# Optimization experiments

Hardware: AMD Instinct MI355X
Metric: run time of the kernel (lower is better)

## Reference

```python
"""Two-layer hybrid streaming-encoder trunk (chunk-causal, CHUNK = 64 frames).

Each layer (pre-norm, plain residual adds):
  h = RMSNorm(x); one combined input projection P = h @ W_in, columns partitioned into
    A: chunked banded softmax attention (own chunk + 8 previous chunks), clipped relative-position bias per head
    B: HGRN2 gated linear recurrence with state expansion and per-layer forget-gate lower bound (chunkwise form)
    C: multi-head latent attention (low-rank compressed q / kv, decoupled rotary key), block-causal over chunks
    G: three per-channel sigmoid gate logits (one D_MODEL-wide gate per branch)
  x += W_out( sum_n sigmoid(G_n) * (y_n @ W_br[n]) )
  x += W2 relu(W1 RMSNorm(x))^2
Final RMSNorm.
Inputs: x (BATCH, SEQ, D_MODEL) float32, positions (BATCH, SEQ) int32 absolute frame indices,
per-layer weights stacked on a leading DEPTH axis. Output: (BATCH, SEQ, D_MODEL).
"""
import jax, jax.numpy as jnp
from jax import lax

D_MODEL = 1024
BATCH = 4
SEQ = 8192
DEPTH = 2

CHUNK = 64
EPS = 1e-6

A_HEADS = 8
A_HEAD_DIM = 64
A_WIDTH = A_HEADS * A_HEAD_DIM
A_LEFT_CHUNKS = 8
A_MAX_REL = 128

B_HEADS = 8
B_KEY_DIM = 64
B_VAL_DIM = 64
B_KWIDTH = B_HEADS * B_KEY_DIM
B_VWIDTH = B_HEADS * B_VAL_DIM

C_HEADS = 8
C_Q_RANK = 256
C_KV_RANK = 128
C_NOPE = 64
C_ROPE = 32
C_V = 64
C_WIDTH = C_HEADS * C_V
C_QBLOCK = 128
ROPE_BASE = 10000.0

N_BRANCH = 3
BRANCH_WIDTH = 512
D_FF = 4 * D_MODEL

IN_SPLIT_SIZES = (A_WIDTH, A_WIDTH, A_WIDTH,
                  B_KWIDTH, B_KWIDTH, B_VWIDTH, B_VWIDTH,
                  C_Q_RANK, C_KV_RANK, C_ROPE,
                  N_BRANCH * D_MODEL)
IN_COLS = sum(IN_SPLIT_SIZES)


def rmsnorm(x, g):
    x32 = x.astype(jnp.float32)
    y = x32 * lax.rsqrt(jnp.mean(jnp.square(x32), axis=-1, keepdims=True) + EPS)
    return (y * g.astype(jnp.float32)).astype(x.dtype)


def rope(x, cos, sin):
    x1, x2 = jnp.split(x.astype(jnp.float32), 2, axis=-1)
    return jnp.concatenate([x1 * cos - x2 * sin, x2 * cos + x1 * sin], axis=-1).astype(x.dtype)


def chunked_relpos_attention(q, k, v, rel_table):
    bsz, seq, heads, dh = q.shape
    n_chunks = seq // CHUNK
    pad = A_LEFT_CHUNKS * CHUNK
    band = pad + CHUNK
    k_pad = jnp.pad(k, ((0, 0), (pad, 0), (0, 0), (0, 0)))
    v_pad = jnp.pad(v, ((0, 0), (pad, 0), (0, 0), (0, 0)))
    qi = jnp.arange(CHUNK)[:, None]
    kj = jnp.arange(band)[None, :]
    rel = jnp.clip(qi + pad - kj, -A_MAX_REL, A_MAX_REL) + A_MAX_REL
    bias = rel_table.astype(jnp.float32)[:, rel]
    q_chunks = q.reshape(bsz, n_chunks, CHUNK, heads, dh).transpose(1, 0, 2, 3, 4)
    scale = dh ** -0.5

    def one_chunk(args):
        c, q_blk = args
        k_band = lax.dynamic_slice_in_dim(k_pad, c * CHUNK, band, axis=1)
        v_band = lax.dynamic_slice_in_dim(v_pad, c * CHUNK, band, axis=1)
        s = jnp.einsum('bqhd,bkhd->bhqk', q_blk, k_band).astype(jnp.float32) * scale + bias
        valid = kj >= pad - c * CHUNK
        s = jnp.where(valid[None, None], s, -jnp.inf)
        p = jax.nn.softmax(s, axis=-1).astype(v.dtype)
        return jnp.einsum('bhqk,bkhd->bqhd', p, v_band)

    out = lax.map(one_chunk, (jnp.arange(n_chunks), q_chunks))
    return out.transpose(1, 0, 2, 3, 4).reshape(bsz, seq, heads * dh)


def hgrn2_recurrence(q, f_logit, i_val, g, lower_bound, norm_g):
    bsz, seq, _ = q.shape
    n_chunks = seq // CHUNK
    f32 = jnp.float32

    def to_chunks(t, d):
        return t.astype(f32).reshape(bsz, n_chunks, CHUNK, B_HEADS, d).transpose(1, 0, 3, 2, 4)

    z = to_chunks(f_logit, B_KEY_DIM)
    lb = lower_bound.reshape(1, B_HEADS, 1, B_KEY_DIM)
    log_f = jnp.logaddexp(jnp.log(lb), jnp.log1p(-lb) + jax.nn.log_sigmoid(z))
    k = (1.0 - lb) * jax.nn.sigmoid(-z)
    qc = jax.nn.silu(to_chunks(q, B_KEY_DIM))
    vc = to_chunks(i_val, B_VAL_DIM)
    causal = jnp.tril(jnp.ones((CHUNK, CHUNK), dtype=bool))[None, None, :, :, None]

    def step(state, blk):
        q_b, k_b, lf_b, v_b = blk
        cum = jnp.cumsum(lf_b, axis=2)
        diff = cum[:, :, :, None, :] - cum[:, :, None, :, :]
        decay = jnp.exp(jnp.where(causal, diff, -jnp.inf))
        scores = jnp.einsum('bhid,bhjd,bhijd->bhij', q_b, k_b, decay)
        o = (jnp.einsum('bhij,bhjv->bhiv', scores, v_b)
             + jnp.einsum('bhid,bhdv->bhiv', q_b * jnp.exp(cum), state))
        last = cum[:, :, -1:, :]
        state = (jnp.exp(last[:, :, 0, :])[..., None] * state
                 + jnp.einsum('bhjd,bhjv->bhdv', k_b * jnp.exp(last - cum), v_b))
        return state, o

    s0 = jnp.zeros((bsz, B_HEADS, B_KEY_DIM, B_VAL_DIM), f32)
    _, o = lax.scan(step, s0, (qc, k, log_f, vc))
    o = o.transpose(1, 0, 3, 2, 4).reshape(bsz, seq, B_HEADS, B_VAL_DIM)
    o = rmsnorm(o, norm_g) * jax.nn.silu(g.astype(f32).reshape(bsz, seq, B_HEADS, B_VAL_DIM))
    return o.reshape(bsz, seq, B_VWIDTH).astype(q.dtype)


def mla_attention(c_q, c_kv, k_rope_raw, positions, q_norm_g, kv_norm_g, w_uq, w_ukv):
    bsz, seq, _ = c_q.shape
    q = (rmsnorm(c_q, q_norm_g) @ w_uq).reshape(bsz, seq, C_HEADS, C_NOPE + C_ROPE)
    kv = (rmsnorm(c_kv, kv_norm_g) @ w_ukv).reshape(bsz, seq, C_HEADS, C_NOPE + C_V)
    q_nope, q_rope = q[..., :C_NOPE], q[..., C_NOPE:]
    k_nope, v = kv[..., :C_NOPE], kv[..., C_NOPE:]
    inv_freq = ROPE_BASE ** (-jnp.arange(0, C_ROPE, 2, dtype=jnp.float32) / C_ROPE)
    ang = positions.astype(jnp.float32)[..., None] * inv_freq
    cos, sin = jnp.cos(ang)[:, :, None, :], jnp.sin(ang)[:, :, None, :]
    q_rope = rope(q_rope, cos, sin)
    k_rope = rope(k_rope_raw[:, :, None, :], cos, sin)[:, :, 0, :]
    n_blocks = seq // C_QBLOCK

    def blocks(t):
        return t.reshape(bsz, n_blocks, C_QBLOCK, C_HEADS, t.shape[-1]).transpose(1, 0, 2, 3, 4)

    key_chunk = jnp.arange(seq) // CHUNK
    scale = (C_NOPE + C_ROPE) ** -0.5

    def one_block(args):
        blk, qn, qr = args
        s = (jnp.einsum('bqhd,bkhd->bhqk', qn, k_nope)
             + jnp.einsum('bqhr,bkr->bhqk', qr, k_rope)).astype(jnp.float32) * scale
        q_chunk = (blk * C_QBLOCK + jnp.arange(C_QBLOCK)) // CHUNK
        mask = key_chunk[None, :] <= q_chunk[:, None]
        s = jnp.where(mask[None, None], s, -jnp.inf)
        p = jax.nn.softmax(s, axis=-1).astype(v.dtype)
        return jnp.einsum('bhqk,bkhd->bqhd', p, v)

    out = lax.map(one_block, (jnp.arange(n_blocks), blocks(q_nope), blocks(q_rope)))
    return out.transpose(1, 0, 2, 3, 4).reshape(bsz, seq, C_WIDTH)


def setup_inputs(seed: int = 0) -> dict:
    key = jax.random.key(seed)
    ks = jax.random.split(key, 20)
    f32 = jnp.float32

    def nrm(k, shape, fan_in):
        return jax.random.normal(k, shape, f32) * (fan_in ** -0.5)

    def gain(k, shape):
        return 1.0 + 0.05 * jax.random.normal(k, shape, f32)

    x = jax.random.normal(ks[0], (BATCH, SEQ, D_MODEL), f32)
    offset = jax.random.randint(ks[1], (BATCH, 1), 0, 4096, dtype=jnp.int32)
    positions = offset + jnp.arange(SEQ, dtype=jnp.int32)[None, :]
    return {
        'x': x,
        'positions': positions,
        'norm_mix_g': gain(ks[2], (DEPTH, D_MODEL)),
        'w_in': nrm(ks[3], (DEPTH, D_MODEL, IN_COLS), D_MODEL),
        'rel_bias': 0.2 * jax.random.normal(ks[4], (DEPTH, A_HEADS, 2 * A_MAX_REL + 1), f32),
        'hgrn_lb_logits': jax.random.normal(ks[5], (DEPTH, B_KWIDTH), f32),
        'hgrn_norm_g': gain(ks[6], (DEPTH, B_VAL_DIM)),
        'mla_q_norm_g': gain(ks[7], (DEPTH, C_Q_RANK)),
        'mla_kv_norm_g': gain(ks[8], (DEPTH, C_KV_RANK)),
        'mla_w_uq': nrm(ks[9], (DEPTH, C_Q_RANK, C_HEADS * (C_NOPE + C_ROPE)), C_Q_RANK),
        'mla_w_ukv': nrm(ks[10], (DEPTH, C_KV_RANK, C_HEADS * (C_NOPE + C_V)), C_KV_RANK),
        'w_branch': nrm(ks[11], (DEPTH, N_BRANCH, BRANCH_WIDTH, D_MODEL), BRANCH_WIDTH),
        'w_out': nrm(ks[12], (DEPTH, D_MODEL, D_MODEL), D_MODEL),
        'norm_ffn_g': gain(ks[13], (DEPTH, D_MODEL)),
        'w_ff1': nrm(ks[14], (DEPTH, D_MODEL, D_FF), D_MODEL),
        'w_ff2': nrm(ks[15], (DEPTH, D_FF, D_MODEL), D_FF),
        'final_norm_g': gain(ks[16], (D_MODEL,)),
    }


def reference(x, positions, norm_mix_g, w_in, rel_bias, hgrn_lb_logits, hgrn_norm_g,
              mla_q_norm_g, mla_kv_norm_g, mla_w_uq, mla_w_ukv, w_branch, w_out,
              norm_ffn_g, w_ff1, w_ff2, final_norm_g):
    bsz, seq, _ = x.shape
    p_lb = jax.nn.softmax(hgrn_lb_logits.astype(jnp.float32), axis=0)
    lb_all = jnp.cumsum(p_lb, axis=0)
    lb_all = lb_all - lb_all[0:1]

    for l in range(DEPTH):
        h = rmsnorm(x, norm_mix_g[l])
        proj = h @ w_in[l]
        parts = []
        start = 0
        for size in IN_SPLIT_SIZES:
            parts.append(proj[..., start:start + size])
            start += size
        a_q, a_k, a_v, b_q, b_f, b_i, b_g, c_q, c_kv, c_kr, gate_logits = parts

        y_a = chunked_relpos_attention(
            a_q.reshape(bsz, seq, A_HEADS, A_HEAD_DIM),
            a_k.reshape(bsz, seq, A_HEADS, A_HEAD_DIM),
            a_v.reshape(bsz, seq, A_HEADS, A_HEAD_DIM),
            rel_bias[l])
        y_b = hgrn2_recurrence(b_q, b_f, b_i, b_g, lb_all[l], hgrn_norm_g[l])
        y_c = mla_attention(c_q, c_kv, c_kr, positions, mla_q_norm_g[l], mla_kv_norm_g[l],
                            mla_w_uq[l], mla_w_ukv[l])

        branches = jnp.stack([y_a.astype(h.dtype), y_b.astype(h.dtype), y_c.astype(h.dtype)], axis=2)
        up = jnp.einsum('bsnw,nwd->bsnd', branches, w_branch[l])
        gates = jax.nn.sigmoid(gate_logits.reshape(bsz, seq, N_BRANCH, D_MODEL))
        merged = jnp.sum(gates * up, axis=2)
        x = x + merged @ w_out[l]

        h2 = rmsnorm(x, norm_ffn_g[l])
        x = x + jnp.square(jax.nn.relu(h2 @ w_ff1[l])) @ w_ff2[l]

    return rmsnorm(x, final_norm_g)
```

## Files before the change

kernel.hip:

```cpp
#include <hip/hip_runtime.h>
#include <hip/hip_cooperative_groups.h>
#include <cstdio>
#include <cstdint>
namespace cg = cooperative_groups;

#define LAS __attribute__((address_space(3)))
typedef unsigned short bf16_t;
typedef short bf16x8 __attribute__((ext_vector_type(8)));
typedef float f32x4 __attribute__((ext_vector_type(4)));
typedef float f32x16 __attribute__((ext_vector_type(16)));
typedef unsigned u32x4 __attribute__((ext_vector_type(4)));
typedef unsigned u32x2 __attribute__((ext_vector_type(2)));
typedef float f32x2_t __attribute__((ext_vector_type(2)));
typedef __bf16 bf16x2_t __attribute__((ext_vector_type(2)));

__device__ __forceinline__ unsigned pk2(float lo, float hi) { f32x2_t v = {lo, hi}; bf16x2_t b = __builtin_convertvector(v, bf16x2_t); return __builtin_bit_cast(unsigned, b); }
__device__ __forceinline__ bf16_t f2bf(float f) { return (bf16_t)(pk2(f, 0.f) & 0xffffu); }
__device__ __forceinline__ float bflo(unsigned w) { return __uint_as_float(w << 16); }
__device__ __forceinline__ float bfhi(unsigned w) { return __uint_as_float(w & 0xffff0000u); }
__device__ __forceinline__ float ex2(float x) { return __builtin_amdgcn_exp2f(x); }
__device__ __forceinline__ float sigm(float x) { return __builtin_amdgcn_rcpf(1.0f + ex2(-1.4426950408889634f * x)); }
__device__ __forceinline__ int crow(int r, int hi) { return (r & 3) + 8 * (r >> 2) + 4 * hi; }
__device__ __forceinline__ float shx(float v, int mask, int lane) { return __int_as_float(__builtin_amdgcn_ds_bpermute((lane ^ mask) << 2, __float_as_int(v))); }
__device__ __forceinline__ float wave_sum(float v, int lane) {
#pragma unroll
    for (int o = 1; o < 64; o <<= 1) v += shx(v, o, lane);
    return v;
}
#define LDS_WAIT() asm volatile("s_waitcnt lgkmcnt(0)" ::: "memory")
#define MFMA32(a, b, c) __builtin_amdgcn_mfma_f32_32x32x16_bf16((a), (b), (c), 0, 0, 0)

namespace pg8 {
constexpr int BM = 256, BK = 64, HALF = 128, HTB = HALF * BK * 2, STAGE_BYTES = 8 * HTB, NXCD = 8, WGM = 8;
__host__ __device__ __forceinline__ int lds_byte(int r, int c) { const int st = (r >> 4) * 2 + (c >> 5), rr = r & 15, cc = c & 31, ob = rr * 64 + cc * 2; return st * 1024 + (ob ^ (((ob >> 9) & 1) << 5)); }
__host__ __device__ __forceinline__ void stage_rc(int b, int& R, int& C) { const int st = b / 1024, sb = b % 1024, swz = sb ^ (((sb >> 9) & 1) << 5); R = (st >> 1) * 16 + swz / 64; C = (st & 1) * 32 + (swz % 64) / 2; }
__host__ __device__ __forceinline__ int perm32(int rho) { const int n = rho >> 4, i = rho & 15; return 8 * (i >> 2) + 4 * n + (i & 3); }

struct Unit { int pm, pn, z; };
struct Gemm { const bf16_t* A; const bf16_t* Bt; int M, N, K, lda, ldb; size_t za, zb; };

struct StaticOrder {
    int nM, nN, nwg, G, c;
    __device__ void init(int M, int N, int G_, int c_) { nM = M / BM; nN = N / BM; nwg = nM * nN; G = G_; c = c_; }
    __device__ bool next(int i, Unit& u) const {
        const long L = (long)i * G + c; if (L >= nwg) return false;
        int wgid = (int)L; { const int q = nwg / NXCD, r = nwg % NXCD, xcd = wgid % NXCD, off = wgid / NXCD; wgid = (xcd < r ? xcd * (q + 1) : r * (q + 1) + (xcd - r) * q) + off; }
        const int nig = WGM * nN, gid = wgid / nig, fm = gid * WGM, gsz = (nM - fm) < WGM ? (nM - fm) : WGM;
        u.pm = fm + ((wgid % nig) % gsz); u.pn = (wgid % nig) / gsz; u.z = 0; return true;
    }
};
struct BranchOrder {
    int G, c;
    __device__ bool next(int i, Unit& u) const {
        const int p = (i / 3) * G + c; if (p >= 256) return false;
        const int xcd = p & 7, off = p >> 3; u.pm = xcd * 8 + (off >> 2); u.pn = off & 3; u.z = i % 3; return true;
    }
};

template <int ACT0, int ACT1> struct EpiSplit {
    static constexpr bool PERM = true;
    bf16_t* O0; int ld0; int nsplit; bf16_t* O1; int ld1;
    __device__ __forceinline__ void operator()(const f32x4 (&acc)[2][2][4][2], const Unit& u, int wr, int wc, int fr, int fq) const {
        const bool first = u.pn < nsplit;
        bf16_t* base = first ? O0 : O1; const int ldc = first ? ld0 : ld1; const int colt = (first ? u.pn : u.pn - nsplit) * BM;
        const int act = first ? ACT0 : ACT1;
        const int row0 = u.pm * BM + wr * 64 + fr, col0 = colt + wc * 32 + 8 * fq;
#pragma unroll
        for (int ai = 0; ai < 2; ++ai)
#pragma unroll
            for (int m = 0; m < 4; ++m) { bf16_t* rowp = base + (size_t)(row0 + ai * HALF + m * 16) * ldc + col0;
#pragma unroll
                for (int bj = 0; bj < 2; ++bj) { f32x4 v0 = acc[ai][bj][m][0], v1 = acc[ai][bj][m][1];
                    if (act == 1) {
#pragma unroll
                        for (int e = 0; e < 4; ++e) { v0[e] = sigm(v0[e]); v1[e] = sigm(v1[e]); }
                    } else if (act == 2) {
#pragma unroll
                        for (int e = 0; e < 4; ++e) { const float a = fmaxf(v0[e], 0.f), b = fmaxf(v1[e], 0.f); v0[e] = a * a; v1[e] = b * b; }
                    }
                    u32x4 w; w.x = pk2(v0[0], v0[1]); w.y = pk2(v0[2], v0[3]); w.z = pk2(v1[0], v1[1]); w.w = pk2(v1[2], v1[3]);
                    *(u32x4*)(rowp + bj * HALF) = w; } }
    }
};
struct EpiBranch {
    static constexpr bool PERM = true;
    const bf16_t* Gt; bf16_t* Mg;
    __device__ __forceinline__ void operator()(const f32x4 (&acc)[2][2][4][2], const Unit& u, int wr, int wc, int fr, int fq) const {
        const int row0 = u.pm * BM + wr * 64 + fr, col0 = u.pn * BM + wc * 32 + 8 * fq;
#pragma unroll
        for (int ai = 0; ai < 2; ++ai)
#pragma unroll
            for (int m = 0; m < 4; ++m) { const size_t row = (size_t)(row0 + ai * HALF + m * 16);
#pragma unroll
                for (int bj = 0; bj < 2; ++bj) { const f32x4 v0 = acc[ai][bj][m][0], v1 = acc[ai][bj][m][1];
                    const u32x4 g = *(const u32x4*)(Gt + row * 3072 + u.z * 1024 + col0 + bj * HALF);
                    bf16_t* mp = Mg + row * 1024 + col0 + bj * HALF;
                    u32x4 pv = (u32x4){0u, 0u, 0u, 0u}; if (u.z > 0) pv = *(const u32x4*)mp;
                    float o[8];
                    o[0] = bflo(pv.x) + bflo(g.x) * v0[0]; o[1] = bfhi(pv.x) + bfhi(g.x) * v0[1]; o[2] = bflo(pv.y) + bflo(g.y) * v0[2]; o[3] = bfhi(pv.y) + bfhi(g.y) * v0[3];
                    o[4] = bflo(pv.z) + bflo(g.z) * v1[0]; o[5] = bfhi(pv.z) + bfhi(g.z) * v1[1]; o[6] = bflo(pv.w) + bflo(g.w) * v1[2]; o[7] = bfhi(pv.w) + bfhi(g.w) * v1[3];
                    u32x4 w; w.x = pk2(o[0], o[1]); w.y = pk2(o[2], o[3]); w.z = pk2(o[4], o[5]); w.w = pk2(o[6], o[7]);
                    *(u32x4*)mp = w; } }
    }
};
struct EpiResid {
    static constexpr bool PERM = true;
    const float* base; float* out;
    __device__ __forceinline__ void operator()(const f32x4 (&acc)[2][2][4][2], const Unit& u, int wr, int wc, int fr, int fq) const {
        const int row0 = u.pm * BM + wr * 64 + fr, col0 = u.pn * BM + wc * 32 + 8 * fq;
#pragma unroll
        for (int ai = 0; ai < 2; ++ai)
#pragma unroll
            for (int m = 0; m < 4; ++m) { const size_t off = (size_t)(row0 + ai * HALF + m * 16) * 1024 + col0;
#pragma unroll
                for (int bj = 0; bj < 2; ++bj) { const f32x4 b0 = *(const f32x4*)(base + off + bj * HALF), b1 = *(const f32x4*)(base + off + bj * HALF + 4);
                    *(f32x4*)(out + off + bj * HALF) = b0 + acc[ai][bj][m][0]; *(f32x4*)(out + off + bj * HALF + 4) = b1 + acc[ai][bj][m][1]; } }
    }
};

template <class Epi, class Sched>
__device__ __forceinline__ void gemm_phase(LAS unsigned char* lds, const Gemm g, const Sched& S, const Epi& E) {
    int tid = threadIdx.x; asm volatile("" : "+v"(tid));
    const int wid = __builtin_amdgcn_readfirstlane(tid >> 6), lane = tid & 63, wr = wid >> 2, wc = wid & 3, fr = lane & 15, fq = lane >> 4;
    const int K = g.K, nt = K / BK;
    unsigned voffA[2], voffB[2];
#pragma unroll
    for (int i = 0; i < 2; ++i) { int R, C; stage_rc(tid * 16 + i * 8192, R, C); const int Rb = Epi::PERM ? ((R & ~31) + perm32(R & 31)) : R;
        voffA[i] = (unsigned)(R * g.lda + C) * 2u; voffB[i] = (unsigned)(Rb * g.ldb + C) * 2u; }
    const size_t kstep = (size_t)(BK * 2);
    const size_t hstepA = (size_t)HALF * g.lda * 2, hstepB = (size_t)HALF * g.ldb * 2;
    const size_t tstepA = 2 * hstepA, tstepB = 2 * hstepB;
    const unsigned ldsw = (unsigned)wid * 1024u;
    const int aoff = lds_byte(wr * 64 + fr, fq * 8), boff = lds_byte(wc * 32 + fr, fq * 8);
#define PG8_SA(b, h) (((b) * 2 + (h)) * HTB)
#define PG8_SB(b, h) ((4 + (b) * 2 + (h)) * HTB)
#define PG8_STAGE(bufoff, gbase, voff) do { _Pragma("unroll") for (int _i = 0; _i < 2; ++_i) \
        __builtin_amdgcn_global_load_lds((const unsigned*)((const char*)(gbase) + (voff)[_i]), (LAS unsigned*)(lds + (bufoff) + ldsw + _i * 8192), 16, 0, 0); } while (0)
#define PG8_LDA(dst, b, h) do { _Pragma("unroll") for (int m = 0; m < 4; ++m) _Pragma("unroll") for (int k = 0; k < 2; ++k) dst[m][k] = *(const LAS bf16x8*)(lds + PG8_SA(b, h) + aoff + m * 2048 + k * 1024); } while (0)
#define PG8_LDB(dst, b, h) do { _Pragma("unroll") for (int n = 0; n < 2; ++n) _Pragma("unroll") for (int k = 0; k < 2; ++k) dst[n][k] = *(const LAS bf16x8*)(lds + PG8_SB(b, h) + boff + n * 2048 + k * 1024); } while (0)
#define PG8_MMA(ai, bj, At, Bt) do { __builtin_amdgcn_s_setprio(1); _Pragma("unroll") for (int m = 0; m < 4; ++m) _Pragma("unroll") for (int n = 0; n < 2; ++n) _Pragma("unroll") for (int k = 0; k < 2; ++k) \
        acc[ai][bj][m][n] = __builtin_amdgcn_mfma_f32_16x16x32_bf16(Bt[n][k], At[m][k], acc[ai][bj][m][n], 0, 0, 0); __builtin_amdgcn_s_setprio(0); } while (0)
#define PG8_WAIT_V(n) asm volatile("s_waitcnt vmcnt(" #n ")" ::: "memory")
#define PG8_WAIT_L(n) asm volatile("s_waitcnt lgkmcnt(" #n ")" ::: "memory")
#define PG8_BAR __builtin_amdgcn_s_barrier()
#define PG8_SCHED __builtin_amdgcn_sched_barrier(0)
    Unit cur, nxt; int ui = 0;
    if (!S.next(0, cur)) return;
    f32x4 acc[2][2][4][2];
#pragma unroll
    for (int a = 0; a < 2; ++a)
#pragma unroll
        for (int b = 0; b < 2; ++b)
#pragma unroll
            for (int m = 0; m < 4; ++m)
#pragma unroll
                for (int n = 0; n < 2; ++n) acc[a][b][m][n] = (f32x4){0.f, 0.f, 0.f, 0.f};
    bf16x8 At[4][2], B0[2][2], B1[2][2];
    const char* cA = (const char*)g.A + (size_t)cur.pm * tstepA + (size_t)cur.z * g.za; const char* cB = (const char*)g.Bt + (size_t)cur.pn * tstepB + (size_t)cur.z * g.zb;
    PG8_STAGE(PG8_SB(0, 0), cB, voffB); PG8_STAGE(PG8_SB(0, 1), cB + hstepB, voffB); PG8_STAGE(PG8_SA(0, 0), cA, voffA); PG8_STAGE(PG8_SA(0, 1), cA + hstepA, voffA);
    if (wr == 1) PG8_BAR;
    PG8_WAIT_V(2); PG8_BAR;
    PG8_STAGE(PG8_SB(1, 0), cB + kstep, voffB); PG8_STAGE(PG8_SA(1, 0), cA + kstep, voffA); PG8_STAGE(PG8_SB(1, 1), cB + hstepB + kstep, voffB);
    PG8_WAIT_V(6); PG8_BAR;
    for (;;) {
        const bool has_next = S.next(ui + 1, nxt);
        const char* nA = has_next ? (const char*)g.A + (size_t)nxt.pm * tstepA + (size_t)nxt.z * g.za : cA; const char* nB = has_next ? (const char*)g.Bt + (size_t)nxt.pn * tstepB + (size_t)nxt.z * g.zb : cB;
        for (int t = 0; t < nt; t += 2) {
            const bool last = (t == nt - 2);
            const char* a1 = cA + (size_t)(t + 1) * kstep;
            const char* a2 = last ? nA : cA + (size_t)(t + 2) * kstep; const char* b2 = last ? nB : cB + (size_t)(t + 2) * kstep;
            const char* a3 = a2 + kstep; const char* b3 = b2 + kstep;
            PG8_LDB(B0, 0, 0); PG8_LDB(B1, 0, 1); PG8_SCHED; PG8_LDA(At, 0, 0); PG8_STAGE(PG8_SA(1, 1), a1 + hstepA, voffA);
            PG8_WAIT_V(8); PG8_WAIT_L(0); PG8_BAR; PG8_MMA(0, 0, At, B0); PG8_MMA(0, 1, At, B1); PG8_BAR; PG8_SCHED;
            PG8_LDA(At, 0, 1); PG8_STAGE(PG8_SB(0, 0), b2, voffB); PG8_STAGE(PG8_SB(0, 1), b2 + hstepB, voffB); PG8_STAGE(PG8_SA(0, 0), a2, voffA);
            PG8_WAIT_V(8); PG8_WAIT_L(0); PG8_BAR; PG8_MMA(1, 0, At, B0); PG8_MMA(1, 1, At, B1); PG8_BAR; PG8_SCHED;
            PG8_LDB(B0, 1, 0); PG8_LDB(B1, 1, 1); PG8_SCHED; PG8_LDA(At, 1, 0); PG8_STAGE(PG8_SA(0, 1), a2 + hstepA, voffA);
            PG8_WAIT_V(8); PG8_WAIT_L(0); PG8_BAR; PG8_MMA(0, 0, At, B0); PG8_MMA(0, 1, At, B1); PG8_BAR; PG8_SCHED;
            PG8_LDA(At, 1, 1); PG8_STAGE(PG8_SB(1, 0), b3, voffB); PG8_STAGE(PG8_SB(1, 1), b3 + hstepB, voffB); PG8_STAGE(PG8_SA(1, 0), a3, voffA);
            PG8_WAIT_V(8); PG8_WAIT_L(0); PG8_BAR; PG8_MMA(1, 0, At, B0); PG8_MMA(1, 1, At, B1); PG8_BAR; PG8_SCHED;
        }
        if (wr == 0) PG8_BAR;
        { int t2_ = threadIdx.x; asm volatile("" : "+v"(t2_)); E(acc, cur, wr, wc, t2_ & 15, (t2_ >> 4) & 3); }
        if (!has_next) break;
#pragma unroll
        for (int a = 0; a < 2; ++a)
#pragma unroll
            for (int b = 0; b < 2; ++b)
#pragma unroll
                for (int m = 0; m < 4; ++m)
#pragma unroll
                    for (int n = 0; n < 2; ++n) acc[a][b][m][n] = (f32x4){0.f, 0.f, 0.f, 0.f};
        cur = nxt; cA = nA; cB = nB; ++ui;
        if (wr == 1) PG8_BAR;
    }
    PG8_WAIT_V(0);
    PG8_BAR;
#undef PG8_SA
#undef PG8_SB
#undef PG8_STAGE
#undef PG8_LDA
#undef PG8_LDB
#undef PG8_MMA
#undef PG8_WAIT_V
#undef PG8_WAIT_L
#undef PG8_BAR
#undef PG8_SCHED
}
}

constexpr int DM = 1024, SEQ = 8192, MTOT = 32768, MH = 16384, NIN = 7168, FF = 4096;
constexpr float EPS = 1e-6f, LOG2E = 1.4426950408889634f;
constexpr int LDS_BYTES = 147456;
constexpr size_t MiB = 1u << 20;
constexpr size_t WS_CTL = 0;
constexpr size_t WS_W = 1 * MiB, W_LAYER = 36 * MiB;
constexpr size_t WO_IN = 0, WO_QK = 14 * MiB, WO_V = 15 * MiB, WO_BR = 16 * MiB, WO_OUT = 19 * MiB, WO_F1 = 21 * MiB, WO_F2 = 29 * MiB;
constexpr size_t W_LAYER_REAL = 37 * MiB;
constexpr size_t WS_XN = 80 * MiB;
constexpr size_t WS_CAT = 112 * MiB;
constexpr size_t WS_KR = 124 * MiB;
constexpr size_t WS_CS = 125 * MiB;
constexpr size_t WS_P = 144 * MiB;
constexpr size_t WS_G = 272 * MiB;
constexpr size_t WS_Q = 368 * MiB;
constexpr size_t WS_KN = 392 * MiB;
constexpr size_t WS_VT = 408 * MiB;
constexpr size_t WS_Y = 424 * MiB;
constexpr size_t WS_MG = 472 * MiB;
constexpr size_t WS_H = 144 * MiB;
static_assert(WS_W + 2 * W_LAYER_REAL <= WS_XN, "weights fit");

#define OPAQUE_TID(t) int t = threadIdx.x; asm volatile("" : "+v"(t))
__device__ __forceinline__ void norm_rows_bf16(const float* x, const float* g, bf16_t* dst, int rows, int NGW) {
    OPAQUE_TID(tid_); const int lane = tid_ & 63, gw = blockIdx.x * 8 + __builtin_amdgcn_readfirstlane(tid_ >> 6);
    for (int m = gw; m < rows; m += NGW) {
        const f32x4* xr = (const f32x4*)(x + (size_t)m * DM) + lane;
        f32x4 v[4]; float s = 0.f;
#pragma unroll
        for (int j = 0; j < 4; ++j) { v[j] = xr[64 * j]; s += (v[j].x * v[j].x + v[j].y * v[j].y) + (v[j].z * v[j].z + v[j].w * v[j].w); }
        const float r = 1.0f / sqrtf(wave_sum(s, lane) * (1.0f / DM) + EPS);
        unsigned long long* o8 = (unsigned long long*)(dst + (size_t)m * DM) + lane;
#pragma unroll
        for (int j = 0; j < 4; ++j) { const f32x4 gg = ((const f32x4*)g)[lane + 64 * j];
            o8[64 * j] = (unsigned long long)pk2(v[j].x * r * gg.x, v[j].y * r * gg.y) | ((unsigned long long)pk2(v[j].z * r * gg.z, v[j].w * r * gg.w) << 32); }
    }
}
__device__ __forceinline__ void norm_rows_f32_inplace(float* x, const float* g, int rows, int NGW) {
    OPAQUE_TID(tid_); const int lane = tid_ & 63, gw = blockIdx.x * 8 + __builtin_amdgcn_readfirstlane(tid_ >> 6);
    for (int m = gw; m < rows; m += NGW) {
        f32x4* xr = (f32x4*)(x + (size_t)m * DM) + lane;
        f32x4 v[4]; float s = 0.f;
#pragma unroll
        for (int j = 0; j < 4; ++j) { v[j] = xr[64 * j]; s += (v[j].x * v[j].x + v[j].y * v[j].y) + (v[j].z * v[j].z + v[j].w * v[j].w); }
        const float r = 1.0f / sqrtf(wave_sum(s, lane) * (1.0f / DM) + EPS);
#pragma unroll
        for (int j = 0; j < 4; ++j) { const f32x4 gg = ((const f32x4*)g)[lane + 64 * j]; xr[64 * j] = v[j] * r * gg; }
    }
}
__device__ __forceinline__ void mla_prep(const bf16_t* P, const int* pos, const float* gq, const float* gkv, bf16_t* cat, bf16_t* kr, float* cs, int NGW) {
    OPAQUE_TID(tid_); const int lane = tid_ & 63, gw = blockIdx.x * 8 + __builtin_amdgcn_readfirstlane(tid_ >> 6);
    for (int m = gw; m < MH; m += NGW) {
        const bf16_t* prow = P + (size_t)m * 4096 + 3584;
        { const u32x2 w = *(const u32x2*)(prow + 4 * lane);
          const float a = bflo(w.x), b = bfhi(w.x), c = bflo(w.y), d = bfhi(w.y);
          const float r = 1.0f / sqrtf(wave_sum((a * a + b * b) + (c * c + d * d), lane) * (1.0f / 256.0f) + EPS);
          const f32x4 gg = ((const f32x4*)gq)[lane];
          u32x2 o; o.x = pk2(a * r * gg.x, b * r * gg.y); o.y = pk2(c * r * gg.z, d * r * gg.w);
          *(u32x2*)(cat + (size_t)m * 384 + 4 * lane) = o; }
        { const unsigned w = *(const unsigned*)(prow + 256 + 2 * lane);
          const float a = bflo(w), b = bfhi(w);
          const float r = 1.0f / sqrtf(wave_sum(a * a + b * b, lane) * (1.0f / 128.0f) + EPS);
          *(unsigned*)(cat + (size_t)m * 384 + 256 + 2 * lane) = pk2(a * r * gkv[2 * lane], b * r * gkv[2 * lane + 1]); }
        if (lane < 16) {
            const float x1 = __uint_as_float((unsigned)prow[384 + lane] << 16), x2 = __uint_as_float((unsigned)prow[400 + lane] << 16);
            const float invf = exp2f(-(float)lane * 0.83048202372184059f);
            double fr = (double)pos[m] * (double)invf * 0.15915494309189535;
            fr -= rint(fr);
            const float c = __builtin_amdgcn_cosf((float)fr), s = __builtin_amdgcn_sinf((float)fr);
            cs[(size_t)m * 32 + lane] = c; cs[(size_t)m * 32 + 16 + lane] = s;
            kr[(size_t)m * 32 + lane] = f2bf(x1 * c - x2 * s); kr[(size_t)m * 32 + 16 + lane] = f2bf(x2 * c + x1 * s);
        }
    }
}

constexpr int VP = 72;
template <int ND0, int KP>
__device__ __forceinline__ void qk_tile(const LAS unsigned char* Ks, const bf16x8 (&qf)[ND0], f32x16& p0, f32x16& p1, int r32, int hi) {
#pragma unroll
    for (int r = 0; r < 16; ++r) { p0[r] = 0.f; p1[r] = 0.f; }
#pragma unroll
    for (int d0 = 0; d0 < ND0; ++d0) {
        const bf16x8 a0 = *(const LAS bf16x8*)(Ks + r32 * (KP * 2) + (16 * d0 + 8 * hi) * 2);
        const bf16x8 a1 = *(const LAS bf16x8*)(Ks + (r32 + 32) * (KP * 2) + (16 * d0 + 8 * hi) * 2);
        p0 = MFMA32(a0, qf[d0], p0); p1 = MFMA32(a1, qf[d0], p1);
    }
}
__device__ __forceinline__ void softmax_pv(f32x16& p0, f32x16& p1, f32x16 (&o)[2], float& m_run, float& l_run, const LAS unsigned char* Vts, LAS float* sc, int r32, int hi) {
    float mx = fmaxf(p0[0], p1[0]);
#pragma unroll
    for (int r = 1; r < 16; ++r) mx = fmaxf(mx, fmaxf(p0[r], p1[r]));
    mx = fmaxf(mx, shx(mx, 32, r32 + 32 * hi));
    const float mn = fmaxf(m_run, mx);
    const float alpha = ex2(m_run - mn);
    m_run = mn;
    float s = 0.f;
#pragma unroll
    for (int r = 0; r < 16; ++r) { p0[r] = ex2(p0[r] - mn); p1[r] = ex2(p1[r] - mn); s += p0[r] + p1[r]; }
    l_run = l_run * alpha + s;
    if (hi == 0) sc[r32] = alpha;
    LDS_WAIT();
#pragma unroll
    for (int g4 = 0; g4 < 4; ++g4) { const f32x4 a = *(const LAS f32x4*)(sc + 8 * g4 + 4 * hi);
#pragma unroll
        for (int e = 0; e < 4; ++e) { o[0][4 * g4 + e] *= a[e]; o[1][4 * g4 + e] *= a[e]; } }
    LDS_WAIT();
#pragma unroll
    for (int ks = 0; ks < 4; ++ks) {
        u32x4 pw;
        if (ks == 0) pw = (u32x4){pk2(p0[0], p0[1]), pk2(p0[2], p0[3]), pk2(p0[4], p0[5]), pk2(p0[6], p0[7])};
        else if (ks == 1) pw = (u32x4){pk2(p0[8], p0[9]), pk2(p0[10], p0[11]), pk2(p0[12], p0[13]), pk2(p0[14], p0[15])};
        else if (ks == 2) pw = (u32x4){pk2(p1[0], p1[1]), pk2(p1[2], p1[3]), pk2(p1[4], p1[5]), pk2(p1[6], p1[7])};
        else pw = (u32x4){pk2(p1[8], p1[9]), pk2(p1[10], p1[11]), pk2(p1[12], p1[13]), pk2(p1[14], p1[15])};
        const bf16x8 pa = __builtin_bit_cast(bf16x8, pw);
        const int kvb = 16 * (ks & 1) + 32 * (ks >> 1);
#pragma unroll
        for (int db = 0; db < 2; ++db) {
            const LAS unsigned char* vp = Vts + (32 * db + r32) * (VP * 2) + (kvb + 4 * hi) * 2;
            const u32x2 lo = *(const LAS u32x2*)vp, h2 = *(const LAS u32x2*)(vp + 16);
            const u32x4 vw = (u32x4){lo.x, lo.y, h2.x, h2.y};
            o[db] = MFMA32(pa, __builtin_bit_cast(bf16x8, vw), o[db]);
        }
    }
}
__device__ __forceinline__ void attn_finish(f32x16 (&o)[2], float l_run, bf16_t* y, size_t row0, int ldy, int col0, LAS float* sc, int r32, int hi) {
    const float lt = l_run + shx(l_run, 32, r32 + 32 * hi);
    if (hi == 0) sc[r32] = 1.0f / lt;
    LDS_WAIT();
#pragma unroll
    for (int g4 = 0; g4 < 4; ++g4) { const f32x4 a = *(const LAS f32x4*)(sc + 8 * g4 + 4 * hi);
#pragma unroll
        for (int e = 0; e < 4; ++e) { const int r = 4 * g4 + e; bf16_t* yp = y + (row0 + crow(r, hi)) * ldy + col0 + r32;
            yp[0] = f2bf(o[0][r] * a[e]); yp[32] = f2bf(o[1][r] * a[e]); } }
    LDS_WAIT();
}

__device__ __forceinline__ void mla_unit(const bf16_t* Q, const bf16_t* KN, const bf16_t* KR, const bf16_t* VT, const float* CS, bf16_t* Y, int bl, int h, int qb, LAS unsigned char* lds) {
    OPAQUE_TID(tid);
    constexpr int KP = 104, KBUF = 64 * KP * 2, VBUF = 64 * VP * 2, OFF_V = 2 * KBUF, OFF_SC = OFF_V + 2 * VBUF;
    const int lane = tid & 63, w = __builtin_amdgcn_readfirstlane(tid >> 6), r32 = lane & 31, hi = lane >> 5;
    const size_t rb = (size_t)bl * SEQ;
    LAS float* sc = (LAS float*)(lds + OFF_SC) + w * 32;
    const float QS = 0.10206207261596577f * LOG2E;
    bf16x8 qf[6];
    { const size_t qrow = rb + (size_t)qb * 256 + 32 * w + r32;
      const bf16_t* qp = Q + qrow * 768 + h * 96;
#pragma unroll
      for (int d0 = 0; d0 < 4; ++d0) { const u32x4 raw = *(const u32x4*)(qp + 16 * d0 + 8 * hi);
          u32x4 t; t.x = pk2(bflo(raw.x) * QS, bfhi(raw.x) * QS); t.y = pk2(bflo(raw.y) * QS, bfhi(raw.y) * QS); t.z = pk2(bflo(raw.z) * QS, bfhi(raw.z) * QS); t.w = pk2(bflo(raw.w) * QS, bfhi(raw.w) * QS);
          qf[d0] = __builtin_bit_cast(bf16x8, t); }
      const u32x4 r1 = *(const u32x4*)(qp + 64 + 8 * hi), r2 = *(const u32x4*)(qp + 80 + 8 * hi);
      const f32x4 c0 = *(const f32x4*)(CS + qrow * 32 + 8 * hi), c1 = *(const f32x4*)(CS + qrow * 32 + 8 * hi + 4);
      const f32x4 s0 = *(const f32x4*)(CS + qrow * 32 + 16 + 8 * hi), s1 = *(const f32x4*)(CS + qrow * 32 + 16 + 8 * hi + 4);
      const float x1[8] = {bflo(r1.x), bfhi(r1.x), bflo(r1.y), bfhi(r1.y), bflo(r1.z), bfhi(r1.z), bflo(r1.w), bfhi(r1.w)};
      const float x2[8] = {bflo(r2.x), bfhi(r2.x), bflo(r2.y), bfhi(r2.y), bflo(r2.z), bfhi(r2.z), bflo(r2.w), bfhi(r2.w)};
      const float cc[8] = {c0.x, c0.y, c0.z, c0.w, c1.x, c1.y, c1.z, c1.w}, ss[8] = {s0.x, s0.y, s0.z, s0.w, s1.x, s1.y, s1.z, s1.w};
      float o1[8], o2[8];
#pragma unroll
      for (int i = 0; i < 8; ++i) { o1[i] = (x1[i] * cc[i] - x2[i] * ss[i]) * QS; o2[i] = (x2[i] * cc[i] + x1[i] * ss[i]) * QS; }
      u32x4 t1 = (u32x4){pk2(o1[0], o1[1]), pk2(o1[2], o1[3]), pk2(o1[4], o1[5]), pk2(o1[6], o1[7])}, t2 = (u32x4){pk2(o2[0], o2[1]), pk2(o2[2], o2[3]), pk2(o2[4], o2[5]), pk2(o2[6], o2[7])};
      qf[4] = __builtin_bit_cast(bf16x8, t1); qf[5] = __builtin_bit_cast(bf16x8, t2); }
    const int T = 4 * qb + 4, tmax = 4 * qb + (w >> 1);
    const int krow = tid >> 3, kch = tid & 7;
    const int rrow = (tid & 255) >> 2, rch = tid & 3;
    const bf16_t* knp = KN + (rb + krow) * 512 + h * 64 + 8 * kch;
    const bf16_t* krp = KR + (rb + rrow) * 32 + 8 * rch;
    const bf16_t* vtp = VT + (size_t)(h * 64 + krow) * MH + rb + 8 * kch;
    u32x4 gk, gr = (u32x4){0u, 0u, 0u, 0u}, gv;
#define MLA_LOAD(t) do { gk = *(const u32x4*)(knp + (size_t)(t) * 64 * 512); if (tid < 256) gr = *(const u32x4*)(krp + (size_t)(t) * 64 * 32); gv = *(const u32x4*)(vtp + (size_t)(t) * 64); } while (0)
#define MLA_STORE(b) do { *(LAS u32x4*)(lds + (b) * KBUF + krow * (KP * 2) + kch * 16) = gk; if (tid < 256) *(LAS u32x4*)(lds + (b) * KBUF + rrow * (KP * 2) + 128 + rch * 16) = gr; \
        *(LAS u32x4*)(lds + OFF_V + (b) * VBUF + krow * (VP * 2) + kch * 16) = gv; } while (0)
    f32x16 o[2];
#pragma unroll
    for (int r = 0; r < 16; ++r) { o[0][r] = 0.f; o[1][r] = 0.f; }
    float m_run = -INFINITY, l_run = 0.f;
    MLA_LOAD(0); MLA_STORE(0);
    __syncthreads();
    for (int t = 0; t < T; ++t) {
        if (t + 1 < T) MLA_LOAD(t + 1);
        if (t <= tmax) {
            f32x16 p0, p1;
            qk_tile<6, KP>(lds + (t & 1) * KBUF, qf, p0, p1, r32, hi);
            softmax_pv(p0, p1, o, m_run, l_run, lds + OFF_V + (t & 1) * VBUF, sc, r32, hi);
        }
        if (t + 1 < T) MLA_STORE((t + 1) & 1);
        __syncthreads();
    }
#undef MLA_LOAD
#undef MLA_STORE
    attn_finish(o, l_run, Y, rb + (size_t)qb * 256 + 32 * w, 1536, 1024 + h * 64, sc, r32, hi);
    __syncthreads();
}

__device__ __forceinline__ void bandattn_unit(const bf16_t* P, const float* relb  , bf16_t* Y, int bl, int h, int grp, LAS unsigned char* lds) {
    OPAQUE_TID(tid);
    constexpr int KP = 72, KBUF = 64 * KP * 2, VBUF = 64 * VP * 2, OFF_V = 2 * KBUF, OFF_SC = OFF_V + 2 * VBUF, OFF_TB = OFF_SC + 8 * 128;
    const int lane = tid & 63, w = __builtin_amdgcn_readfirstlane(tid >> 6), r32 = lane & 31, hi = lane >> 5;
    const size_t rb = (size_t)bl * SEQ;
    LAS float* sc = (LAS float*)(lds + OFF_SC) + w * 32;
    LAS float* tb = (LAS float*)(lds + OFF_TB);
    if (tid < 257) tb[tid] = relb[tid] * LOG2E;
    const float QS = 0.125f * LOG2E;
    bf16x8 qf[4];
    { const size_t qrow = rb + (size_t)grp * 256 + 32 * w + r32;
      const bf16_t* qp = P + qrow * 4096 + h * 64;
#pragma unroll
      for (int d0 = 0; d0 < 4; ++d0) { const u32x4 raw = *(const u32x4*)(qp + 16 * d0 + 8 * hi);
          u32x4 t; t.x = pk2(bflo(raw.x) * QS, bfhi(raw.x) * QS); t.y = pk2(bflo(raw.y) * QS, bfhi(raw.y) * QS); t.z = pk2(bflo(raw.z) * QS, bfhi(raw.z) * QS); t.w = pk2(bflo(raw.w) * QS, bfhi(raw.w) * QS);
          qf[d0] = __builtin_bit_cast(bf16x8, t); } }
    const int c = 4 * grp + (w >> 1);
    const int kc0 = (4 * grp - 8) > 0 ? (4 * grp - 8) : 0, kc1 = 4 * grp + 3;
    const int krow = tid >> 3, kch = tid & 7;
    const int vkv = tid & 63, vch = tid >> 6;
    const bf16_t* kp = P + (rb + krow) * 4096 + 512 + h * 64 + 8 * kch;
    const bf16_t* vp = P + (rb + vkv) * 4096 + 1024 + h * 64 + 8 * vch;
    u32x4 gk, gv;
#define BA_LOAD(kc) do { gk = *(const u32x4*)(kp + (size_t)(kc) * 64 * 4096); gv = *(const u32x4*)(vp + (size_t)(kc) * 64 * 4096); } while (0)
#define BA_STORE(b) do { *(LAS u32x4*)(lds + (b) * KBUF + krow * (KP * 2) + kch * 16) = gk; \
        LAS bf16_t* vd = (LAS bf16_t*)(lds + OFF_V + (b) * VBUF) + (8 * vch) * VP + vkv; \
        vd[0 * VP] = (bf16_t)(gv.x & 0xffffu); vd[1 * VP] = (bf16_t)(gv.x >> 16); vd[2 * VP] = (bf16_t)(gv.y & 0xffffu); vd[3 * VP] = (bf16_t)(gv.y >> 16); \
        vd[4 * VP] = (bf16_t)(gv.z & 0xffffu); vd[5 * VP] = (bf16_t)(gv.z >> 16); vd[6 * VP] = (bf16_t)(gv.w & 0xffffu); vd[7 * VP] = (bf16_t)(gv.w >> 16); } while (0)
    f32x16 o[2];
#pragma unroll
    for (int r = 0; r < 16; ++r) { o[0][r] = 0.f; o[1][r] = 0.f; }
    float m_run = -INFINITY, l_run = 0.f;
    BA_LOAD(kc0); BA_STORE(0);
    __syncthreads();
    const int qpos = 64 * c + 32 * (w & 1) + r32;
    for (int kc = kc0, it = 0; kc <= kc1; ++kc, ++it) {
        if (kc + 1 <= kc1) BA_LOAD(kc + 1);
        if (kc >= c - 8 && kc <= c) {
            f32x16 p0, p1;
            qk_tile<4, KP>(lds + (it & 1) * KBUF, qf, p0, p1, r32, hi);
            if (c - kc >= 3) { const float bb = tb[256];
#pragma unroll
                for (int r = 0; r < 16; ++r) { p0[r] += bb; p1[r] += bb; }
            } else {
#pragma unroll
                for (int r = 0; r < 16; ++r) { const int d0 = qpos - (64 * kc + crow(r, hi));
                    int i0 = d0 < -128 ? -128 : (d0 > 128 ? 128 : d0), i1 = (d0 - 32) < -128 ? -128 : ((d0 - 32) > 128 ? 128 : (d0 - 32));
                    p0[r] += tb[i0 + 128]; p1[r] += tb[i1 + 128]; }
            }
            softmax_pv(p0, p1, o, m_run, l_run, lds + OFF_V + (it & 1) * VBUF, sc, r32, hi);
        }
        if (kc + 1 <= kc1) BA_STORE((it + 1) & 1);
        __syncthreads();
    }
#undef BA_LOAD
#undef BA_STORE
    attn_finish(o, l_run, Y, rb + (size_t)grp * 256 + 32 * w, 1536, h * 64, sc, r32, hi);
    __syncthreads();
}

__device__ __forceinline__ void hgrn_unit(const bf16_t* P, const float* lbl  , const float* ng  , bf16_t* Y, int layer, int bl, int h, LAS unsigned char* lds) {
    OPAQUE_TID(tid);
    constexpr int RP = 144;
    constexpr int O_LF = 0, O_SEG = 16384, O_QT = 18432, O_KT = 27648, O_QH = 36864, O_KH = 46080, O_VT = 55296, O_ST0 = 64512, O_ST1 = 73728, O_OB = 82944, O_DL = 100352;
    const int lane = tid & 63, w = __builtin_amdgcn_readfirstlane(tid >> 6), r32 = lane & 31, hi = lane >> 5;
    const int j = tid >> 3, c8 = tid & 7;
    const size_t rb = (size_t)bl * SEQ;
    LAS float* LF = (LAS float*)(lds + O_LF); LAS float* SEG = (LAS float*)(lds + O_SEG); LAS float* OB = (LAS float*)(lds + O_OB); LAS float* DL = (LAS float*)(lds + O_DL);
    float lbv[8], ngv[8];
#pragma unroll
    for (int i = 0; i < 8; ++i) { const int d = h * 64 + 8 * c8 + i; lbv[i] = (layer == 0) ? 0.f : sigm(lbl[512 + d] - lbl[d]); ngv[i] = ng[8 * c8 + i]; }
    for (int u = tid; u < 9216 / 4; u += 512) ((LAS unsigned*)(lds + O_ST0))[u] = 0u;
    f32x16 st;
#pragma unroll
    for (int r = 0; r < 16; ++r) st[r] = 0.f;
    const bf16_t* base = P + (rb + j) * 4096 + h * 64 + 8 * c8;
    u32x4 nq = *(const u32x4*)(base + 1536), nf = *(const u32x4*)(base + 2048), ni = *(const u32x4*)(base + 2560), ngt = *(const u32x4*)(base + 3072);
    __syncthreads();
#pragma unroll 1
    for (int c = 0; c < 128; ++c) {
        const u32x4 rq = nq, rf = nf, ri = ni, rg = ngt;
        if (c + 1 < 128) { const bf16_t* nb = base + (size_t)(c + 1) * 64 * 4096; nq = *(const u32x4*)(nb + 1536); nf = *(const u32x4*)(nb + 2048); ni = *(const u32x4*)(nb + 2560); ngt = *(const u32x4*)(nb + 3072); }
        float kk[8];
        { const float z[8] = {bflo(rf.x), bfhi(rf.x), bflo(rf.y), bfhi(rf.y), bflo(rf.z), bfhi(rf.z), bflo(rf.w), bfhi(rf.w)};
          float lf[8];
#pragma unroll
          for (int i = 0; i < 8; ++i) { const float sg = sigm(z[i]); const float f = lbv[i] + (1.0f - lbv[i]) * sg; lf[i] = fmaxf(__builtin_amdgcn_logf(f), -80.0f); kk[i] = (1.0f - lbv[i]) * (1.0f - sg); }
          *(LAS f32x4*)(LF + j * 64 + 8 * c8) = (f32x4){lf[0], lf[1], lf[2], lf[3]}; *(LAS f32x4*)(LF + j * 64 + 8 * c8 + 4) = (f32x4){lf[4], lf[5], lf[6], lf[7]}; }
        __syncthreads();
        { const int d = tid & 63, sg = tid >> 6; float v[8];
#pragma unroll
          for (int k = 0; k < 8; ++k) v[k] = LF[(8 * sg + k) * 64 + d];
#pragma unroll
          for (int k = 1; k < 8; ++k) v[k] += v[k - 1];
#pragma unroll
          for (int k = 0; k < 8; ++k) LF[(8 * sg + k) * 64 + d] = v[k];
          SEG[sg * 64 + d] = v[7]; }
        __syncthreads();
        { const int sg = j >> 3;
          float off[8], tot[8], mid[8];
#pragma unroll
          for (int i = 0; i < 8; ++i) { off[i] = 0.f; tot[i] = 0.f; mid[i] = 0.f; }
#pragma unroll
          for (int s2 = 0; s2 < 8; ++s2) { const f32x4 a = *(const LAS f32x4*)(SEG + s2 * 64 + 8 * c8), b = *(const LAS f32x4*)(SEG + s2 * 64 + 8 * c8 + 4);
              const float v8[8] = {a.x, a.y, a.z, a.w, b.x, b.y, b.z, b.w};
#pragma unroll
              for (int i = 0; i < 8; ++i) { if (s2 < sg) off[i] += v8[i]; tot[i] += v8[i]; if (s2 == 3) mid[i] = tot[i]; } }
          const f32x4 ca = *(const LAS f32x4*)(LF + j * 64 + 8 * c8), cb = *(const LAS f32x4*)(LF + j * 64 + 8 * c8 + 4);
          const float cl[8] = {ca.x, ca.y, ca.z, ca.w, cb.x, cb.y, cb.z, cb.w};
          const float qr[8] = {bflo(rq.x), bfhi(rq.x), bflo(rq.y), bfhi(rq.y), bflo(rq.z), bfhi(rq.z), bflo(rq.w), bfhi(rq.w)};
          float qt[8], kt[8], qh[8], kh[8];
#pragma unroll
          for (int i = 0; i < 8; ++i) { const float cum = cl[i] + off[i]; const float qs = qr[i] * sigm(qr[i]);
              qt[i] = qs * ex2(cum - mid[i]); kt[i] = kk[i] * ex2(mid[i] - cum); qh[i] = qs * ex2(cum); kh[i] = kk[i] * ex2(tot[i] - cum); }
          *(LAS u32x4*)(lds + O_QT + j * RP + c8 * 16) = (u32x4){pk2(qt[0], qt[1]), pk2(qt[2], qt[3]), pk2(qt[4], qt[5]), pk2(qt[6], qt[7])};
          *(LAS u32x4*)(lds + O_KT + j * RP + c8 * 16) = (u32x4){pk2(kt[0], kt[1]), pk2(kt[2], kt[3]), pk2(kt[4], kt[5]), pk2(kt[6], kt[7])};
          *(LAS u32x4*)(lds + O_QH + j * RP + c8 * 16) = (u32x4){pk2(qh[0], qh[1]), pk2(qh[2], qh[3]), pk2(qh[4], qh[5]), pk2(qh[6], qh[7])};
          LAS bf16_t* khp = (LAS bf16_t*)(lds + O_KH) + (8 * c8) * 72 + j;
          LAS bf16_t* vtp = (LAS bf16_t*)(lds + O_VT) + (8 * c8) * 72 + j;
          const unsigned vw[4] = {ri.x, ri.y, ri.z, ri.w};
#pragma unroll
          for (int i = 0; i < 8; ++i) { khp[i * 72] = f2bf(kh[i]); vtp[i * 72] = (bf16_t)((i & 1) ? (vw[i >> 1] >> 16) : (vw[i >> 1] & 0xffffu)); }
          if (j == 0) { *(LAS f32x4*)(DL + 8 * c8) = (f32x4){ex2(tot[0]), ex2(tot[1]), ex2(tot[2]), ex2(tot[3])}; *(LAS f32x4*)(DL + 8 * c8 + 4) = (f32x4){ex2(tot[4]), ex2(tot[5]), ex2(tot[6]), ex2(tot[7])}; } }
        __syncthreads();
        { const LAS unsigned char* STc = lds + ((c & 1) ? O_ST1 : O_ST0);
          LAS unsigned char* STn = lds + ((c & 1) ? O_ST0 : O_ST1);
          if (w < 4) {
              const int I = w >> 1, DV = w & 1;
              f32x16 o;
#pragma unroll
              for (int r = 0; r < 16; ++r) o[r] = 0.f;
#pragma unroll
              for (int ks = 0; ks < 4; ++ks) { const bf16x8 a = *(const LAS bf16x8*)(lds + O_QH + (32 * I + r32) * RP + (16 * ks + 8 * hi) * 2);
                  const bf16x8 b = *(const LAS bf16x8*)(STc + (32 * DV + r32) * RP + (16 * ks + 8 * hi) * 2); o = MFMA32(a, b, o); }
              for (int J = 0; J <= I; ++J) {
                  f32x16 p;
#pragma unroll
                  for (int r = 0; r < 16; ++r) p[r] = 0.f;
#pragma unroll
                  for (int ks = 0; ks < 4; ++ks) { const bf16x8 a = *(const LAS bf16x8*)(lds + O_KT + (32 * J + r32) * RP + (16 * ks + 8 * hi) * 2);
                      const bf16x8 b = *(const LAS bf16x8*)(lds + O_QT + (32 * I + r32) * RP + (16 * ks + 8 * hi) * 2); p = MFMA32(a, b, p); }
                  if (J == I) {
#pragma unroll
                      for (int r = 0; r < 16; ++r) if (crow(r, hi) > r32) p[r] = 0.f;
                  }
#pragma unroll
                  for (int k2 = 0; k2 < 2; ++k2) {
                      u32x4 pw;
                      if (k2 == 0) pw = (u32x4){pk2(p[0], p[1]), pk2(p[2], p[3]), pk2(p[4], p[5]), pk2(p[6], p[7])};
                      else pw = (u32x4){pk2(p[8], p[9]), pk2(p[10], p[11]), pk2(p[12], p[13]), pk2(p[14], p[15])};
                      const LAS unsigned char* vp = lds + O_VT + (32 * DV + r32) * RP + (32 * J + 16 * k2 + 4 * hi) * 2;
                      const u32x2 lo = *(const LAS u32x2*)vp, h2 = *(const LAS u32x2*)(vp + 16);
                      const u32x4 vw4 = (u32x4){lo.x, lo.y, h2.x, h2.y};
                      o = MFMA32(__builtin_bit_cast(bf16x8, pw), __builtin_bit_cast(bf16x8, vw4), o);
                  }
              }
#pragma unroll
              for (int r = 0; r < 16; ++r) OB[(32 * I + crow(r, hi)) * 68 + 32 * DV + r32] = o[r];
          } else {
              const int ww = w - 4, Dt = ww >> 1, DV = ww & 1;
#pragma unroll
              for (int g4 = 0; g4 < 4; ++g4) { const f32x4 dl = *(const LAS f32x4*)(DL + 32 * Dt + 8 * g4 + 4 * hi);
#pragma unroll
                  for (int e = 0; e < 4; ++e) st[4 * g4 + e] *= dl[e]; }
#pragma unroll
              for (int ks = 0; ks < 4; ++ks) { const bf16x8 a = *(const LAS bf16x8*)(lds + O_KH + (32 * Dt + r32) * RP + (16 * ks + 8 * hi) * 2);
                  const bf16x8 b = *(const LAS bf16x8*)(lds + O_VT + (32 * DV + r32) * RP + (16 * ks + 8 * hi) * 2); st = MFMA32(a, b, st); }
#pragma unroll
              for (int g4 = 0; g4 < 4; ++g4) *(LAS u32x2*)(STn + (32 * DV + r32) * RP + (32 * Dt + 8 * g4 + 4 * hi) * 2) = (u32x2){pk2(st[4 * g4], st[4 * g4 + 1]), pk2(st[4 * g4 + 2], st[4 * g4 + 3])};
          } }
        __syncthreads();
        { const f32x4 a = *(const LAS f32x4*)(OB + j * 68 + 8 * c8), b = *(const LAS f32x4*)(OB + j * 68 + 8 * c8 + 4);
          const float ov[8] = {a.x, a.y, a.z, a.w, b.x, b.y, b.z, b.w};
          float ss = 0.f;
#pragma unroll
          for (int i = 0; i < 8; ++i) ss += ov[i] * ov[i];
          ss += shx(ss, 1, lane); ss += shx(ss, 2, lane); ss += shx(ss, 4, lane);
          const float r = 1.0f / sqrtf(ss * (1.0f / 64.0f) + EPS);
          const float gr[8] = {bflo(rg.x), bfhi(rg.x), bflo(rg.y), bfhi(rg.y), bflo(rg.z), bfhi(rg.z), bflo(rg.w), bfhi(rg.w)};
          float ou[8];
#pragma unroll
          for (int i = 0; i < 8; ++i) ou[i] = ov[i] * r * ngv[i] * (gr[i] * sigm(gr[i]));
          *(u32x4*)(Y + (rb + (size_t)c * 64 + j) * 1536 + 512 + h * 64 + 8 * c8) = (u32x4){pk2(ou[0], ou[1]), pk2(ou[2], ou[3]), pk2(ou[4], ou[5]), pk2(ou[6], ou[7])}; }
    }
    __syncthreads();
}

__device__ __forceinline__ void tr_item(const float* W, int ldw, int k0, int nsrc0, bf16_t* WT, int ldt, int nrow0, LAS float* scr, int lane, bool zero) {
    if (!zero) {
#pragma unroll 8
        for (int i = 0; i < 32; ++i) { const int kk = 2 * i + (lane >> 5); scr[kk * 33 + (lane & 31)] = W[(size_t)(k0 + kk) * ldw + nsrc0 + (lane & 31)]; }
    }
    LDS_WAIT();
    const int c = lane & 7;
#pragma unroll
    for (int jj = 0; jj < 4; ++jj) { const int n = (lane >> 3) + 8 * jj; const LAS float* s = scr + (8 * c) * 33 + n;
        u32x4 o = (u32x4){0u, 0u, 0u, 0u};
        if (!zero) { o.x = pk2(s[0 * 33], s[1 * 33]); o.y = pk2(s[2 * 33], s[3 * 33]); o.z = pk2(s[4 * 33], s[5 * 33]); o.w = pk2(s[6 * 33], s[7 * 33]); }
        *(u32x4*)(WT + (size_t)(nrow0 + n) * ldt + k0 + 8 * c) = o; }
    LDS_WAIT();
}

struct Args { const float* in[17]; float* out; unsigned char* ws; };

__global__ void __launch_bounds__(512, 2) fwd_kernel(Args a) {
    extern __shared__ __attribute__((aligned(16))) unsigned char lds_raw[];
    cg::grid_group grid = cg::this_grid();
    LAS unsigned char* lds = (LAS unsigned char*)lds_raw;
    const int G = gridDim.x, NGW = G * 8;
    unsigned char* ws = a.ws;
    {
        OPAQUE_TID(tid); const int lane = tid & 63, wave = __builtin_amdgcn_readfirstlane(tid >> 6), gw = blockIdx.x * 8 + wave;
        LAS float* scr = (LAS float*)(lds + wave * 16384);
        constexpr int I_IN = 16 * 224, I_BR = 768, I_OUT = 512, I_F1 = 2048, I_F2 = 2048, I_L = I_IN + I_BR + I_OUT + I_F1 + I_F2;
        for (int it = gw; it < 2 * I_L; it += NGW) {
            const int l = it / I_L; int r = it % I_L;
            unsigned char* wl = ws + WS_W + (size_t)l * W_LAYER_REAL;
            if (r < I_IN) { const int kb = r / 224, nb = r % 224, n0 = 32 * nb; const bool zero = (n0 >= 4000 && n0 < 4096); const int ns = n0 < 4000 ? n0 : n0 - 96;
                tr_item(a.in[3] + (size_t)l * 1024 * 7072, 7072, 64 * kb, zero ? 0 : ns, (bf16_t*)(wl + WO_IN), 1024, n0, scr, lane, zero); continue; }
            r -= I_IN;
            if (r < I_BR) { const int z = r / 256, rr = r % 256, kb = rr / 32, nb = rr % 32;
                tr_item(a.in[11] + ((size_t)l * 3 + z) * 512 * 1024, 1024, 64 * kb, 32 * nb, (bf16_t*)(wl + WO_BR) + (size_t)z * 1024 * 512, 512, 32 * nb, scr, lane, false); continue; }
            r -= I_BR;
            if (r < I_OUT) { const int kb = r / 32, nb = r % 32; tr_item(a.in[12] + (size_t)l * 1024 * 1024, 1024, 64 * kb, 32 * nb, (bf16_t*)(wl + WO_OUT), 1024, 32 * nb, scr, lane, false); continue; }
            r -= I_OUT;
            if (r < I_F1) { const int kb = r / 128, nb = r % 128; tr_item(a.in[14] + (size_t)l * 1024 * 4096, 4096, 64 * kb, 32 * nb, (bf16_t*)(wl + WO_F1), 1024, 32 * nb, scr, lane, false); continue; }
            r -= I_F1;
            { const int kb = r / 32, nb = r % 32; tr_item(a.in[15] + (size_t)l * 4096 * 1024, 1024, 64 * kb, 32 * nb, (bf16_t*)(wl + WO_F2), 4096, 32 * nb, scr, lane, false); }
        }
        const int gt = blockIdx.x * 512 + tid, GT_ = G * 512;
        for (int idx = gt; idx < 2 * 86016; idx += GT_) {
            const int l = idx / 86016; int r = idx % 86016;
            unsigned char* wl = ws + WS_W + (size_t)l * W_LAYER_REAL;
            const float* wuq = a.in[9] + (size_t)l * 256 * 768; const float* wukv = a.in[10] + (size_t)l * 128 * 1024;
            float v[8]; bf16_t* dst;
            if (r < 61440) { const int n = r % 1280, kc = r / 1280; dst = (bf16_t*)(wl + WO_QK) + (size_t)n * 384 + 8 * kc;
#pragma unroll
                for (int i = 0; i < 8; ++i) { const int k = 8 * kc + i;
                    v[i] = (n < 768) ? (k < 256 ? wuq[(size_t)k * 768 + n] : 0.f) : (k >= 256 ? wukv[(size_t)(k - 256) * 1024 + ((n - 768) >> 6) * 128 + ((n - 768) & 63)] : 0.f); }
            } else { r -= 61440; const int n = r % 512, kc = r / 512; dst = (bf16_t*)(wl + WO_V) + (size_t)n * 384 + 8 * kc;
#pragma unroll
                for (int i = 0; i < 8; ++i) { const int k = 8 * kc + i; v[i] = (k >= 256) ? wukv[(size_t)(k - 256) * 1024 + (n >> 6) * 128 + 64 + (n & 63)] : 0.f; }
            }
            *(u32x4*)dst = (u32x4){pk2(v[0], v[1]), pk2(v[2], v[3]), pk2(v[4], v[5]), pk2(v[6], v[7])};
        }
    }
    grid.sync();

#pragma unroll 1
    for (int l = 0; l < 2; ++l) {
        unsigned char* wl = ws + WS_W + (size_t)l * W_LAYER_REAL;
        const bf16_t* Win_t = (const bf16_t*)(wl + WO_IN); const bf16_t* WQK_t = (const bf16_t*)(wl + WO_QK); const bf16_t* WV_t = (const bf16_t*)(wl + WO_V);
        const bf16_t* Wbr_t = (const bf16_t*)(wl + WO_BR); const bf16_t* Wout_t = (const bf16_t*)(wl + WO_OUT); const bf16_t* W1_t = (const bf16_t*)(wl + WO_F1); const bf16_t* W2_t = (const bf16_t*)(wl + WO_F2);
        const float* xin = (l == 0) ? a.in[0] : a.out;
#pragma unroll 1
        for (int hf = 0; hf < 2; ++hf) {
            const size_t R0 = (size_t)hf * MH;
            unsigned char* wsq = a.ws; asm volatile("" : "+s"(wsq));
            unsigned* ctl = (unsigned*)(wsq + WS_CTL);
            bf16_t* XN = (bf16_t*)(wsq + WS_XN); bf16_t* CAT = (bf16_t*)(wsq + WS_CAT); bf16_t* KR = (bf16_t*)(wsq + WS_KR); float* CS = (float*)(wsq + WS_CS);
            bf16_t* P = (bf16_t*)(wsq + WS_P); bf16_t* GT = (bf16_t*)(wsq + WS_G); bf16_t* Q = (bf16_t*)(wsq + WS_Q); bf16_t* KN = (bf16_t*)(wsq + WS_KN); bf16_t* VT = (bf16_t*)(wsq + WS_VT);
            bf16_t* Y = (bf16_t*)(wsq + WS_Y); bf16_t* MG = (bf16_t*)(wsq + WS_MG);
            norm_rows_bf16(xin + R0 * DM, a.in[2] + l * DM, XN, MH, NGW);
            grid.sync();
            { pg8::Gemm g{XN, Win_t, MH, NIN, DM, DM, DM, 0, 0}; pg8::StaticOrder S; S.init(MH, NIN, G, (int)blockIdx.x);
              pg8::EpiSplit<0, 1> E{P, 4096, 16, GT, 3072};
              pg8::gemm_phase(lds, g, S, E); }
            grid.sync();
            mla_prep(P, (const int*)a.in[1] + R0, a.in[7] + l * 256, a.in[8] + l * 128, CAT, KR, CS, NGW);
            grid.sync();
            { pg8::Gemm g{CAT, WQK_t, MH, 1280, 384, 384, 384, 0, 0}; pg8::StaticOrder S; S.init(MH, 1280, G, (int)blockIdx.x);
              pg8::EpiSplit<0, 0> E{Q, 768, 3, KN, 512};
              pg8::gemm_phase(lds, g, S, E); }
            { pg8::Gemm g{WV_t, CAT, 512, MH, 384, 384, 384, 0, 0}; pg8::StaticOrder S; S.init(512, MH, G, (int)blockIdx.x);
              pg8::EpiSplit<0, 0> E{VT, MH, 1 << 30, VT, MH};
              pg8::gemm_phase(lds, g, S, E); }
            grid.sync();
            {
                OPAQUE_TID(tid);
                unsigned* ctr = ctl + 64 * (l * 2 + hf);
                LAS int* slot = (LAS int*)(lds + 131072);
                for (;;) {
                    if (tid == 0) slot[0] = (int)__hip_atomic_fetch_add(ctr, 1u, __ATOMIC_RELAXED, __HIP_MEMORY_SCOPE_AGENT);
                    __syncthreads();
                    const int item = __builtin_amdgcn_readfirstlane(slot[0]);
                    __syncthreads();
                    if (item >= 16 + 512 + 512) break;
                    if (item < 16) hgrn_unit(P, a.in[5], a.in[6] + l * 64, Y, l, item >> 3, item & 7, lds);
                    else if (item < 16 + 512) { const int k = item - 16; mla_unit(Q, KN, KR, VT, CS, Y, (k & 15) >> 3, k & 7, 31 - (k >> 4), lds); }
                    else { const int k = item - 528; bandattn_unit(P, a.in[4] + ((size_t)l * 8 + (k & 7)) * 257, Y, (k & 15) >> 3, k & 7, k >> 4, lds); }
                }
            }
            grid.sync();
            { pg8::Gemm g{Y, Wbr_t, MH, 1024, 512, 1536, 512, (size_t)512 * 2, (size_t)1024 * 512 * 2}; pg8::BranchOrder S{G, (int)blockIdx.x};
              pg8::EpiBranch E{GT, MG};
              pg8::gemm_phase(lds, g, S, E); }
            grid.sync();
            { pg8::Gemm g{MG, Wout_t, MH, DM, DM, DM, DM, 0, 0}; pg8::StaticOrder S; S.init(MH, DM, G, (int)blockIdx.x);
              pg8::EpiResid E{xin + R0 * DM, a.out + R0 * DM};
              pg8::gemm_phase(lds, g, S, E); }
            grid.sync();
        }
        unsigned char* wsf = a.ws; asm volatile("" : "+s"(wsf));
        bf16_t* XN = (bf16_t*)(wsf + WS_XN); bf16_t* HB = (bf16_t*)(wsf + WS_H);
        norm_rows_bf16(a.out, a.in[13] + l * DM, XN, MTOT, NGW);
        grid.sync();
        { pg8::Gemm g{XN, W1_t, MTOT, FF, DM, DM, DM, 0, 0}; pg8::StaticOrder S; S.init(MTOT, FF, G, (int)blockIdx.x);
          pg8::EpiSplit<2, 2> E{HB, FF, 1 << 30, HB, FF};
          pg8::gemm_phase(lds, g, S, E); }
        grid.sync();
        { pg8::Gemm g{HB, W2_t, MTOT, DM, FF, FF, FF, 0, 0}; pg8::StaticOrder S; S.init(MTOT, DM, G, (int)blockIdx.x);
          pg8::EpiResid E{a.out, a.out};
          pg8::gemm_phase(lds, g, S, E); }
        grid.sync();
    }
    norm_rows_f32_inplace(a.out, a.in[16], MTOT, NGW);
}

extern "C" void kernel_launch(void* const* d_in, const int* in_sizes, int n_in, void* d_out, int out_size, void* d_ws, size_t ws_size, hipStream_t stream) {
    static int grid = 0;
    if (grid == 0) {
        int dev = 0, cus = 0, per_cu = 0;
        (void)hipGetDevice(&dev);
        (void)hipDeviceGetAttribute(&cus, hipDeviceAttributeMultiprocessorCount, dev);
        (void)hipFuncSetAttribute((const void*)fwd_kernel, hipFuncAttributeMaxDynamicSharedMemorySize, LDS_BYTES);
        (void)hipOccupancyMaxActiveBlocksPerMultiprocessor(&per_cu, (const void*)fwd_kernel, 512, LDS_BYTES);
        if (per_cu < 1) per_cu = 1;
        grid = cus * per_cu;
        if (ws_size < (size_t)504 * MiB) fprintf(stderr, "kernel_launch: workspace too small (%zu)\n", ws_size);
    }
    (void)hipMemsetAsync((char*)d_ws + WS_CTL, 0, 4096, stream);
    Args a{};
    for (int i = 0; i < 17; ++i) a.in[i] = (const float*)d_in[i];
    a.out = (float*)d_out; a.ws = (unsigned char*)d_ws;
    void* args[] = {&a};
    hipError_t e = hipLaunchCooperativeKernel((void*)fwd_kernel, dim3(grid), dim3(512), args, LDS_BYTES, stream);
    if (e != hipSuccess) fprintf(stderr, "cooperative launch failed: %s (grid %d)\n", hipGetErrorString(e), grid);
}
```

Before: 5.995 ms.

## Split HGRN recurrence into parallel intra-chunk, scan, and output phases

Replaces the per-(batch,head) sequential HGRN unit, which walked 128 chunks serially inside one block, with three phases. First, per-chunk units compute the decayed q/k, the intra-chunk output and the chunk state contributions in parallel. Then a scan across chunks over the state runs on spare blocks alongside the MLA GEMMs. Finally, parallel units apply the carried-in state and the norm/gate. This removes the long serial tail of 16 HGRN items in the dynamic attention phase, at the cost of extra global round-trips through P and a new decay buffer, plus bf16 rounding of the state. The kernel-argument access is also changed to go through a KARGS pointer, and a compile-time probe path is added.

```diff
diff --git a/kernel.hip b/kernel.hip
--- a/kernel.hip
+++ b/kernel.hip
@@ -216,6 +216,7 @@
 constexpr size_t WS_W = 1 * MiB, W_LAYER = 36 * MiB;
 constexpr size_t WO_IN = 0, WO_QK = 14 * MiB, WO_V = 15 * MiB, WO_BR = 16 * MiB, WO_OUT = 19 * MiB, WO_F1 = 21 * MiB, WO_F2 = 29 * MiB;
 constexpr size_t W_LAYER_REAL = 37 * MiB;
+constexpr size_t WS_DL = 75 * MiB;
 constexpr size_t WS_XN = 80 * MiB;
 constexpr size_t WS_CAT = 112 * MiB;
 constexpr size_t WS_KR = 124 * MiB;
@@ -461,129 +462,158 @@
     __syncthreads();
 }
 
-__device__ __forceinline__ void hgrn_unit(const bf16_t* P, const float* lbl  , const float* ng  , bf16_t* Y, int layer, int bl, int h, LAS unsigned char* lds) {
+__device__ __forceinline__ void hgrn_x_unit(bf16_t* P, const float* lbl, float* DLg, int layer, int bl, int h, int c, LAS unsigned char* lds) {
     OPAQUE_TID(tid);
     constexpr int RP = 144;
-    constexpr int O_LF = 0, O_SEG = 16384, O_QT = 18432, O_KT = 27648, O_QH = 36864, O_KH = 46080, O_VT = 55296, O_ST0 = 64512, O_ST1 = 73728, O_OB = 82944, O_DL = 100352;
+    constexpr int O_LF = 0, O_SEG = 16384, O_QT = 18432, O_KT = 27648, O_KH = 36864, O_VT = 46080;
     const int lane = tid & 63, w = __builtin_amdgcn_readfirstlane(tid >> 6), r32 = lane & 31, hi = lane >> 5;
     const int j = tid >> 3, c8 = tid & 7;
+    const size_t rb = (size_t)bl * SEQ + (size_t)c * 64;
+    LAS float* LF = (LAS float*)(lds + O_LF); LAS float* SEG = (LAS float*)(lds + O_SEG);
+    bf16_t* base = P + (rb + j) * 4096 + h * 64 + 8 * c8;
+    const u32x4 rq = *(const u32x4*)(base + 1536), rf = *(const u32x4*)(base + 2048), ri = *(const u32x4*)(base + 2560);
+    float kk[8];
+    { const float z[8] = {bflo(rf.x), bfhi(rf.x), bflo(rf.y), bfhi(rf.y), bflo(rf.z), bfhi(rf.z), bflo(rf.w), bfhi(rf.w)};
+      float lf[8];
+#pragma unroll
+      for (int i = 0; i < 8; ++i) { const int d = h * 64 + 8 * c8 + i; const float lb = (layer == 0) ? 0.f : sigm(lbl[512 + d] - lbl[d]);
+          const float sg = sigm(z[i]); const float f = lb + (1.0f - lb) * sg; lf[i] = fmaxf(__builtin_amdgcn_logf(f), -80.0f); kk[i] = (1.0f - lb) * (1.0f - sg); }
+      *(LAS f32x4*)(LF + j * 64 + 8 * c8) = (f32x4){lf[0], lf[1], lf[2], lf[3]}; *(LAS f32x4*)(LF + j * 64 + 8 * c8 + 4) = (f32x4){lf[4], lf[5], lf[6], lf[7]}; }
+    __syncthreads();
+    { const int d = tid & 63, sg = tid >> 6; float v[8];
+#pragma unroll
+      for (int k = 0; k < 8; ++k) v[k] = LF[(8 * sg + k) * 64 + d];
+#pragma unroll
+      for (int k = 1; k < 8; ++k) v[k] += v[k - 1];
+#pragma unroll
+      for (int k = 0; k < 8; ++k) LF[(8 * sg + k) * 64 + d] = v[k];
+      SEG[sg * 64 + d] = v[7]; }
+    __syncthreads();
+    { const int sg = j >> 3;
+      float off[8], tot[8], mid[8];
+#pragma unroll
+      for (int i = 0; i < 8; ++i) { off[i] = 0.f; tot[i] = 0.f; mid[i] = 0.f; }
+#pragma unroll
+      for (int s2 = 0; s2 < 8; ++s2) { const f32x4 a = *(const LAS f32x4*)(SEG + s2 * 64 + 8 * c8), b = *(const LAS f32x4*)(SEG + s2 * 64 + 8 * c8 + 4);
+          const float v8[8] = {a.x, a.y, a.z, a.w, b.x, b.y, b.z, b.w};
+#pragma unroll
+          for (int i = 0; i < 8; ++i) { if (s2 < sg) off[i] += v8[i]; tot[i] += v8[i]; if (s2 == 3) mid[i] = tot[i]; } }
+      const f32x4 ca = *(const LAS f32x4*)(LF + j * 64 + 8 * c8), cb = *(const LAS f32x4*)(LF + j * 64 + 8 * c8 + 4);
+      const float cl[8] = {ca.x, ca.y, ca.z, ca.w, cb.x, cb.y, cb.z, cb.w};
+      const float qr[8] = {bflo(rq.x), bfhi(rq.x), bflo(rq.y), bfhi(rq.y), bflo(rq.z), bfhi(rq.z), bflo(rq.w), bfhi(rq.w)};
+      float qt[8], kt[8], qh[8], kh[8];
+#pragma unroll
+      for (int i = 0; i < 8; ++i) { const float cum = cl[i] + off[i]; const float qs = qr[i] * sigm(qr[i]);
+          qt[i] = qs * ex2(cum - mid[i]); kt[i] = kk[i] * ex2(mid[i] - cum); qh[i] = qs * ex2(cum); kh[i] = kk[i] * ex2(tot[i] - cum); }
+      *(LAS u32x4*)(lds + O_QT + j * RP + c8 * 16) = (u32x4){pk2(qt[0], qt[1]), pk2(qt[2], qt[3]), pk2(qt[4], qt[5]), pk2(qt[6], qt[7])};
+      *(LAS u32x4*)(lds + O_KT + j * RP + c8 * 16) = (u32x4){pk2(kt[0], kt[1]), pk2(kt[2], kt[3]), pk2(kt[4], kt[5]), pk2(kt[6], kt[7])};
+      *(u32x4*)(base + 1536) = (u32x4){pk2(qh[0], qh[1]), pk2(qh[2], qh[3]), pk2(qh[4], qh[5]), pk2(qh[6], qh[7])};
+      LAS bf16_t* khp = (LAS bf16_t*)(lds + O_KH) + (8 * c8) * 72 + j;
+      LAS bf16_t* vtp = (LAS bf16_t*)(lds + O_VT) + (8 * c8) * 72 + j;
+      const unsigned vw[4] = {ri.x, ri.y, ri.z, ri.w};
+#pragma unroll
+      for (int i = 0; i < 8; ++i) { khp[i * 72] = f2bf(kh[i]); vtp[i * 72] = (bf16_t)((i & 1) ? (vw[i >> 1] >> 16) : (vw[i >> 1] & 0xffffu)); }
+      if (j == 0) { float* dlp = DLg + ((size_t)((bl * 8 + h) * 128 + c)) * 64 + 8 * c8;
+          *(f32x4*)dlp = (f32x4){ex2(tot[0]), ex2(tot[1]), ex2(tot[2]), ex2(tot[3])}; *(f32x4*)(dlp + 4) = (f32x4){ex2(tot[4]), ex2(tot[5]), ex2(tot[6]), ex2(tot[7])}; } }
+    __syncthreads();
+    if (w < 4) {
+        const int I = w >> 1, DV = w & 1;
+        f32x16 o;
+#pragma unroll
+        for (int r = 0; r < 16; ++r) o[r] = 0.f;
+        for (int J = 0; J <= I; ++J) {
+            f32x16 p;
+#pragma unroll
+            for (int r = 0; r < 16; ++r) p[r] = 0.f;
+#pragma unroll
+            for (int ks = 0; ks < 4; ++ks) { const bf16x8 a = *(const LAS bf16x8*)(lds + O_KT + (32 * J + r32) * RP + (16 * ks + 8 * hi) * 2);
+                const bf16x8 b = *(const LAS bf16x8*)(lds + O_QT + (32 * I + r32) * RP + (16 * ks + 8 * hi) * 2); p = MFMA32(a, b, p); }
+            if (J == I) {
+#pragma unroll
+                for (int r = 0; r < 16; ++r) if (crow(r, hi) > r32) p[r] = 0.f;
+            }
+#pragma unroll
+            for (int k2 = 0; k2 < 2; ++k2) {
+                u32x4 pw;
+                if (k2 == 0) pw = (u32x4){pk2(p[0], p[1]), pk2(p[2], p[3]), pk2(p[4], p[5]), pk2(p[6], p[7])};
+                else pw = (u32x4){pk2(p[8], p[9]), pk2(p[10], p[11]), pk2(p[12], p[13]), pk2(p[14], p[15])};
+                const LAS unsigned char* vp = lds + O_VT + (32 * DV + r32) * RP + (32 * J + 16 * k2 + 4 * hi) * 2;
+                const u32x2 lo = *(const LAS u32x2*)vp, h2 = *(const LAS u32x2*)(vp + 16);
+                const u32x4 vw4 = (u32x4){lo.x, lo.y, h2.x, h2.y};
+                o = MFMA32(__builtin_bit_cast(bf16x8, pw), __builtin_bit_cast(bf16x8, vw4), o);
+            }
+        }
+        bf16_t* op = P + (rb + 32 * I) * 4096 + 2048 + h * 64 + 32 * DV + r32;
+#pragma unroll
+        for (int r = 0; r < 16; ++r) op[(size_t)crow(r, hi) * 4096] = f2bf(o[r]);
+    } else {
+        const int ww = w - 4, Dt = ww >> 1, DV = ww & 1;
+        f32x16 zt;
+#pragma unroll
+        for (int r = 0; r < 16; ++r) zt[r] = 0.f;
+#pragma unroll
+        for (int ks = 0; ks < 4; ++ks) { const bf16x8 a = *(const LAS bf16x8*)(lds + O_VT + (32 * DV + r32) * RP + (16 * ks + 8 * hi) * 2);
+            const bf16x8 b = *(const LAS bf16x8*)(lds + O_KH + (32 * Dt + r32) * RP + (16 * ks + 8 * hi) * 2); zt = MFMA32(a, b, zt); }
+        bf16_t* zp = P + (rb + 32 * DV) * 4096 + 2560 + h * 64 + 32 * Dt + r32;
+#pragma unroll
+        for (int r = 0; r < 16; ++r) zp[(size_t)crow(r, hi) * 4096] = f2bf(zt[r]);
+    }
+    __syncthreads();
+}
+__device__ __forceinline__ void hgrn_scan(bf16_t* P, const float* DLg, int slice) {
+    OPAQUE_TID(tid);
+    const int chain = slice >> 3, bl = chain >> 3, h = chain & 7, dv = 8 * (slice & 7) + (tid >> 6), d = tid & 63;
+    bf16_t* p = P + ((size_t)bl * SEQ + dv) * 4096 + 2560 + h * 64 + d;
+    const float* dl = DLg + (size_t)chain * 128 * 64 + d;
+    float s = 0.f;
+#pragma unroll 1
+    for (int c0 = 0; c0 < 128; c0 += 8) {
+        bf16_t z[8]; float e[8];
+#pragma unroll
+        for (int k = 0; k < 8; ++k) { z[k] = p[(size_t)(c0 + k) * 64 * 4096]; e[k] = dl[(c0 + k) * 64]; }
+#pragma unroll
+        for (int k = 0; k < 8; ++k) { s = e[k] * s + __uint_as_float((unsigned)z[k] << 16); p[(size_t)(c0 + k) * 64 * 4096] = f2bf(s); }
+    }
+}
+__device__ __forceinline__ void hgrn_z_unit(const bf16_t* P, const float* ng, bf16_t* Y, int bl, int h, int cp, LAS unsigned char* lds) {
+    OPAQUE_TID(tid);
+    const int lane = tid & 63, w = __builtin_amdgcn_readfirstlane(tid >> 6), r32 = lane & 31, hi = lane >> 5;
     const size_t rb = (size_t)bl * SEQ;
-    LAS float* LF = (LAS float*)(lds + O_LF); LAS float* SEG = (LAS float*)(lds + O_SEG); LAS float* OB = (LAS float*)(lds + O_OB); LAS float* DL = (LAS float*)(lds + O_DL);
-    float lbv[8], ngv[8];
-#pragma unroll
-    for (int i = 0; i < 8; ++i) { const int d = h * 64 + 8 * c8 + i; lbv[i] = (layer == 0) ? 0.f : sigm(lbl[512 + d] - lbl[d]); ngv[i] = ng[8 * c8 + i]; }
-    for (int u = tid; u < 9216 / 4; u += 512) ((LAS unsigned*)(lds + O_ST0))[u] = 0u;
-    f32x16 st;
-#pragma unroll
-    for (int r = 0; r < 16; ++r) st[r] = 0.f;
-    const bf16_t* base = P + (rb + j) * 4096 + h * 64 + 8 * c8;
-    u32x4 nq = *(const u32x4*)(base + 1536), nf = *(const u32x4*)(base + 2048), ni = *(const u32x4*)(base + 2560), ngt = *(const u32x4*)(base + 3072);
-    __syncthreads();
-#pragma unroll 1
-    for (int c = 0; c < 128; ++c) {
-        const u32x4 rq = nq, rf = nf, ri = ni, rg = ngt;
-        if (c + 1 < 128) { const bf16_t* nb = base + (size_t)(c + 1) * 64 * 4096; nq = *(const u32x4*)(nb + 1536); nf = *(const u32x4*)(nb + 2048); ni = *(const u32x4*)(nb + 2560); ngt = *(const u32x4*)(nb + 3072); }
-        float kk[8];
-        { const float z[8] = {bflo(rf.x), bfhi(rf.x), bflo(rf.y), bfhi(rf.y), bflo(rf.z), bfhi(rf.z), bflo(rf.w), bfhi(rf.w)};
-          float lf[8];
-#pragma unroll
-          for (int i = 0; i < 8; ++i) { const float sg = sigm(z[i]); const float f = lbv[i] + (1.0f - lbv[i]) * sg; lf[i] = fmaxf(__builtin_amdgcn_logf(f), -80.0f); kk[i] = (1.0f - lbv[i]) * (1.0f - sg); }
-          *(LAS f32x4*)(LF + j * 64 + 8 * c8) = (f32x4){lf[0], lf[1], lf[2], lf[3]}; *(LAS f32x4*)(LF + j * 64 + 8 * c8 + 4) = (f32x4){lf[4], lf[5], lf[6], lf[7]}; }
-        __syncthreads();
-        { const int d = tid & 63, sg = tid >> 6; float v[8];
-#pragma unroll
-          for (int k = 0; k < 8; ++k) v[k] = LF[(8 * sg + k) * 64 + d];
-#pragma unroll
-          for (int k = 1; k < 8; ++k) v[k] += v[k - 1];
-#pragma unroll
-          for (int k = 0; k < 8; ++k) LF[(8 * sg + k) * 64 + d] = v[k];
-          SEG[sg * 64 + d] = v[7]; }
-        __syncthreads();
-        { const int sg = j >> 3;
-          float off[8], tot[8], mid[8];
-#pragma unroll
-          for (int i = 0; i < 8; ++i) { off[i] = 0.f; tot[i] = 0.f; mid[i] = 0.f; }
-#pragma unroll
-          for (int s2 = 0; s2 < 8; ++s2) { const f32x4 a = *(const LAS f32x4*)(SEG + s2 * 64 + 8 * c8), b = *(const LAS f32x4*)(SEG + s2 * 64 + 8 * c8 + 4);
-              const float v8[8] = {a.x, a.y, a.z, a.w, b.x, b.y, b.z, b.w};
-#pragma unroll
-              for (int i = 0; i < 8; ++i) { if (s2 < sg) off[i] += v8[i]; tot[i] += v8[i]; if (s2 == 3) mid[i] = tot[i]; } }
-          const f32x4 ca = *(const LAS f32x4*)(LF + j * 64 + 8 * c8), cb = *(const LAS f32x4*)(LF + j * 64 + 8 * c8 + 4);
-          const float cl[8] = {ca.x, ca.y, ca.z, ca.w, cb.x, cb.y, cb.z, cb.w};
-          const float qr[8] = {bflo(rq.x), bfhi(rq.x), bflo(rq.y), bfhi(rq.y), bflo(rq.z), bfhi(rq.z), bflo(rq.w), bfhi(rq.w)};
-          float qt[8], kt[8], qh[8], kh[8];
-#pragma unroll
-          for (int i = 0; i < 8; ++i) { const float cum = cl[i] + off[i]; const float qs = qr[i] * sigm(qr[i]);
-              qt[i] = qs * ex2(cum - mid[i]); kt[i] = kk[i] * ex2(mid[i] - cum); qh[i] = qs * ex2(cum); kh[i] = kk[i] * ex2(tot[i] - cum); }
-          *(LAS u32x4*)(lds + O_QT + j * RP + c8 * 16) = (u32x4){pk2(qt[0], qt[1]), pk2(qt[2], qt[3]), pk2(qt[4], qt[5]), pk2(qt[6], qt[7])};
-          *(LAS u32x4*)(lds + O_KT + j * RP + c8 * 16) = (u32x4){pk2(kt[0], kt[1]), pk2(kt[2], kt[3]), pk2(kt[4], kt[5]), pk2(kt[6], kt[7])};
-          *(LAS u32x4*)(lds + O_QH + j * RP + c8 * 16) = (u32x4){pk2(qh[0], qh[1]), pk2(qh[2], qh[3]), pk2(qh[4], qh[5]), pk2(qh[6], qh[7])};
-          LAS bf16_t* khp = (LAS bf16_t*)(lds + O_KH) + (8 * c8) * 72 + j;
-          LAS bf16_t* vtp = (LAS bf16_t*)(lds + O_VT) + (8 * c8) * 72 + j;
-          const unsigned vw[4] = {ri.x, ri.y, ri.z, ri.w};
-#pragma unroll
-          for (int i = 0; i < 8; ++i) { khp[i * 72] = f2bf(kh[i]); vtp[i * 72] = (bf16_t)((i & 1) ? (vw[i >> 1] >> 16) : (vw[i >> 1] & 0xffffu)); }
-          if (j == 0) { *(LAS f32x4*)(DL + 8 * c8) = (f32x4){ex2(tot[0]), ex2(tot[1]), ex2(tot[2]), ex2(tot[3])}; *(LAS f32x4*)(DL + 8 * c8 + 4) = (f32x4){ex2(tot[4]), ex2(tot[5]), ex2(tot[6]), ex2(tot[7])}; } }
-        __syncthreads();
-        { const LAS unsigned char* STc = lds + ((c & 1) ? O_ST1 : O_ST0);
-          LAS unsigned char* STn = lds + ((c & 1) ? O_ST0 : O_ST1);
-          if (w < 4) {
-              const int I = w >> 1, DV = w & 1;
-              f32x16 o;
-#pragma unroll
-              for (int r = 0; r < 16; ++r) o[r] = 0.f;
-#pragma unroll
-              for (int ks = 0; ks < 4; ++ks) { const bf16x8 a = *(const LAS bf16x8*)(lds + O_QH + (32 * I + r32) * RP + (16 * ks + 8 * hi) * 2);
-                  const bf16x8 b = *(const LAS bf16x8*)(STc + (32 * DV + r32) * RP + (16 * ks + 8 * hi) * 2); o = MFMA32(a, b, o); }
-              for (int J = 0; J <= I; ++J) {
-                  f32x16 p;
-#pragma unroll
-                  for (int r = 0; r < 16; ++r) p[r] = 0.f;
-#pragma unroll
-                  for (int ks = 0; ks < 4; ++ks) { const bf16x8 a = *(const LAS bf16x8*)(lds + O_KT + (32 * J + r32) * RP + (16 * ks + 8 * hi) * 2);
-                      const bf16x8 b = *(const LAS bf16x8*)(lds + O_QT + (32 * I + r32) * RP + (16 * ks + 8 * hi) * 2); p = MFMA32(a, b, p); }
-                  if (J == I) {
-#pragma unroll
-                      for (int r = 0; r < 16; ++r) if (crow(r, hi) > r32) p[r] = 0.f;
-                  }
-#pragma unroll
-                  for (int k2 = 0; k2 < 2; ++k2) {
-                      u32x4 pw;
-                      if (k2 == 0) pw = (u32x4){pk2(p[0], p[1]), pk2(p[2], p[3]), pk2(p[4], p[5]), pk2(p[6], p[7])};
-                      else pw = (u32x4){pk2(p[8], p[9]), pk2(p[10], p[11]), pk2(p[12], p[13]), pk2(p[14], p[15])};
-                      const LAS unsigned char* vp = lds + O_VT + (32 * DV + r32) * RP + (32 * J + 16 * k2 + 4 * hi) * 2;
-                      const u32x2 lo = *(const LAS u32x2*)vp, h2 = *(const LAS u32x2*)(vp + 16);
-                      const u32x4 vw4 = (u32x4){lo.x, lo.y, h2.x, h2.y};
-                      o = MFMA32(__builtin_bit_cast(bf16x8, pw), __builtin_bit_cast(bf16x8, vw4), o);
-                  }
-              }
-#pragma unroll
-              for (int r = 0; r < 16; ++r) OB[(32 * I + crow(r, hi)) * 68 + 32 * DV + r32] = o[r];
-          } else {
-              const int ww = w - 4, Dt = ww >> 1, DV = ww & 1;
-#pragma unroll
-              for (int g4 = 0; g4 < 4; ++g4) { const f32x4 dl = *(const LAS f32x4*)(DL + 32 * Dt + 8 * g4 + 4 * hi);
-#pragma unroll
-                  for (int e = 0; e < 4; ++e) st[4 * g4 + e] *= dl[e]; }
-#pragma unroll
-              for (int ks = 0; ks < 4; ++ks) { const bf16x8 a = *(const LAS bf16x8*)(lds + O_KH + (32 * Dt + r32) * RP + (16 * ks + 8 * hi) * 2);
-                  const bf16x8 b = *(const LAS bf16x8*)(lds + O_VT + (32 * DV + r32) * RP + (16 * ks + 8 * hi) * 2); st = MFMA32(a, b, st); }
-#pragma unroll
-              for (int g4 = 0; g4 < 4; ++g4) *(LAS u32x2*)(STn + (32 * DV + r32) * RP + (32 * Dt + 8 * g4 + 4 * hi) * 2) = (u32x2){pk2(st[4 * g4], st[4 * g4 + 1]), pk2(st[4 * g4 + 2], st[4 * g4 + 3])};
-          } }
-        __syncthreads();
-        { const f32x4 a = *(const LAS f32x4*)(OB + j * 68 + 8 * c8), b = *(const LAS f32x4*)(OB + j * 68 + 8 * c8 + 4);
-          const float ov[8] = {a.x, a.y, a.z, a.w, b.x, b.y, b.z, b.w};
-          float ss = 0.f;
-#pragma unroll
-          for (int i = 0; i < 8; ++i) ss += ov[i] * ov[i];
-          ss += shx(ss, 1, lane); ss += shx(ss, 2, lane); ss += shx(ss, 4, lane);
-          const float r = 1.0f / sqrtf(ss * (1.0f / 64.0f) + EPS);
-          const float gr[8] = {bflo(rg.x), bfhi(rg.x), bflo(rg.y), bfhi(rg.y), bflo(rg.z), bfhi(rg.z), bflo(rg.w), bfhi(rg.w)};
-          float ou[8];
-#pragma unroll
-          for (int i = 0; i < 8; ++i) ou[i] = ov[i] * r * ngv[i] * (gr[i] * sigm(gr[i]));
-          *(u32x4*)(Y + (rb + (size_t)c * 64 + j) * 1536 + 512 + h * 64 + 8 * c8) = (u32x4){pk2(ou[0], ou[1]), pk2(ou[2], ou[3]), pk2(ou[4], ou[5]), pk2(ou[6], ou[7])}; }
+    LAS float* OB = (LAS float*)lds;
+    { const int cw = 2 * cp + (w >> 2), I = (w >> 1) & 1, DV = w & 1;
+      f32x16 o;
+#pragma unroll
+      for (int r = 0; r < 16; ++r) o[r] = 0.f;
+      if (cw > 0) {
+          const bf16_t* ap = P + (rb + (size_t)cw * 64 + 32 * I + r32) * 4096 + 1536 + h * 64 + 8 * hi;
+          const bf16_t* bp = P + (rb + (size_t)(cw - 1) * 64 + 32 * DV + r32) * 4096 + 2560 + h * 64 + 8 * hi;
+#pragma unroll
+          for (int ks = 0; ks < 4; ++ks) { const bf16x8 a = *(const bf16x8*)(ap + 16 * ks), b = *(const bf16x8*)(bp + 16 * ks); o = MFMA32(a, b, o); }
+      }
+#pragma unroll
+      for (int r = 0; r < 16; ++r) OB[((w >> 2) * 64 + 32 * I + crow(r, hi)) * 68 + 32 * DV + r32] = o[r]; }
+    __syncthreads();
+    const int c8 = tid & 7;
+    float ngv[8];
+#pragma unroll
+    for (int i = 0; i < 8; ++i) ngv[i] = ng[8 * c8 + i];
+#pragma unroll
+    for (int it = 0; it < 2; ++it) {
+        const int row = it * 64 + (tid >> 3);
+        const bf16_t* pr = P + (rb + (size_t)cp * 128 + row) * 4096 + h * 64 + 8 * c8;
+        const u32x4 oi = *(const u32x4*)(pr + 2048), rg = *(const u32x4*)(pr + 3072);
+        const f32x4 a = *(const LAS f32x4*)(OB + row * 68 + 8 * c8), b = *(const LAS f32x4*)(OB + row * 68 + 8 * c8 + 4);
+        const float ov[8] = {a.x + bflo(oi.x), a.y + bfhi(oi.x), a.z + bflo(oi.y), a.w + bfhi(oi.y), b.x + bflo(oi.z), b.y + bfhi(oi.z), b.z + bflo(oi.w), b.w + bfhi(oi.w)};
+        float ss = 0.f;
+#pragma unroll
+        for (int i = 0; i < 8; ++i) ss += ov[i] * ov[i];
+        ss += shx(ss, 1, lane); ss += shx(ss, 2, lane); ss += shx(ss, 4, lane);
+        const float r = 1.0f / sqrtf(ss * (1.0f / 64.0f) + EPS);
+        const float gr[8] = {bflo(rg.x), bfhi(rg.x), bflo(rg.y), bfhi(rg.y), bflo(rg.z), bfhi(rg.z), bflo(rg.w), bfhi(rg.w)};
+        float ou[8];
+#pragma unroll
+        for (int i = 0; i < 8; ++i) ou[i] = ov[i] * r * ngv[i] * (gr[i] * sigm(gr[i]));
+        *(u32x4*)(Y + (rb + (size_t)cp * 128 + row) * 1536 + 512 + h * 64 + 8 * c8) = (u32x4){pk2(ou[0], ou[1]), pk2(ou[2], ou[3]), pk2(ou[4], ou[5]), pk2(ou[6], ou[7])};
     }
     __syncthreads();
 }
@@ -610,8 +640,11 @@
     cg::grid_group grid = cg::this_grid();
     LAS unsigned char* lds = (LAS unsigned char*)lds_raw;
     const int G = gridDim.x, NGW = G * 8;
-    unsigned char* ws = a.ws;
+    typedef const __attribute__((address_space(4))) Args* KArgs;
+#define KARGS(name) KArgs name = (KArgs)__builtin_amdgcn_kernarg_segment_ptr(); asm volatile("" : "+s"(name))
     {
+        KARGS(ka);
+        unsigned char* ws = ka->ws;
         OPAQUE_TID(tid); const int lane = tid & 63, wave = __builtin_amdgcn_readfirstlane(tid >> 6), gw = blockIdx.x * 8 + wave;
         LAS float* scr = (LAS float*)(lds + wave * 16384);
         constexpr int I_IN = 16 * 224, I_BR = 768, I_OUT = 512, I_F1 = 2048, I_F2 = 2048, I_L = I_IN + I_BR + I_OUT + I_F1 + I_F2;
@@ -619,22 +652,22 @@
             const int l = it / I_L; int r = it % I_L;
             unsigned char* wl = ws + WS_W + (size_t)l * W_LAYER_REAL;
             if (r < I_IN) { const int kb = r / 224, nb = r % 224, n0 = 32 * nb; const bool zero = (n0 >= 4000 && n0 < 4096); const int ns = n0 < 4000 ? n0 : n0 - 96;
-                tr_item(a.in[3] + (size_t)l * 1024 * 7072, 7072, 64 * kb, zero ? 0 : ns, (bf16_t*)(wl + WO_IN), 1024, n0, scr, lane, zero); continue; }
+                tr_item(ka->in[3] + (size_t)l * 1024 * 7072, 7072, 64 * kb, zero ? 0 : ns, (bf16_t*)(wl + WO_IN), 1024, n0, scr, lane, zero); continue; }
             r -= I_IN;
             if (r < I_BR) { const int z = r / 256, rr = r % 256, kb = rr / 32, nb = rr % 32;
-                tr_item(a.in[11] + ((size_t)l * 3 + z) * 512 * 1024, 1024, 64 * kb, 32 * nb, (bf16_t*)(wl + WO_BR) + (size_t)z * 1024 * 512, 512, 32 * nb, scr, lane, false); continue; }
+                tr_item(ka->in[11] + ((size_t)l * 3 + z) * 512 * 1024, 1024, 64 * kb, 32 * nb, (bf16_t*)(wl + WO_BR) + (size_t)z * 1024 * 512, 512, 32 * nb, scr, lane, false); continue; }
             r -= I_BR;
-            if (r < I_OUT) { const int kb = r / 32, nb = r % 32; tr_item(a.in[12] + (size_t)l * 1024 * 1024, 1024, 64 * kb, 32 * nb, (bf16_t*)(wl + WO_OUT), 1024, 32 * nb, scr, lane, false); continue; }
+            if (r < I_OUT) { const int kb = r / 32, nb = r % 32; tr_item(ka->in[12] + (size_t)l * 1024 * 1024, 1024, 64 * kb, 32 * nb, (bf16_t*)(wl + WO_OUT), 1024, 32 * nb, scr, lane, false); continue; }
             r -= I_OUT;
-            if (r < I_F1) { const int kb = r / 128, nb = r % 128; tr_item(a.in[14] + (size_t)l * 1024 * 4096, 4096, 64 * kb, 32 * nb, (bf16_t*)(wl + WO_F1), 1024, 32 * nb, scr, lane, false); continue; }
+            if (r < I_F1) { const int kb = r / 128, nb = r % 128; tr_item(ka->in[14] + (size_t)l * 1024 * 4096, 4096, 64 * kb, 32 * nb, (bf16_t*)(wl + WO_F1), 1024, 32 * nb, scr, lane, false); continue; }
             r -= I_F1;
-            { const int kb = r / 32, nb = r % 32; tr_item(a.in[15] + (size_t)l * 4096 * 1024, 1024, 64 * kb, 32 * nb, (bf16_t*)(wl + WO_F2), 4096, 32 * nb, scr, lane, false); }
+            { const int kb = r / 32, nb = r % 32; tr_item(ka->in[15] + (size_t)l * 4096 * 1024, 1024, 64 * kb, 32 * nb, (bf16_t*)(wl + WO_F2), 4096, 32 * nb, scr, lane, false); }
         }
         const int gt = blockIdx.x * 512 + tid, GT_ = G * 512;
         for (int idx = gt; idx < 2 * 86016; idx += GT_) {
             const int l = idx / 86016; int r = idx % 86016;
             unsigned char* wl = ws + WS_W + (size_t)l * W_LAYER_REAL;
-            const float* wuq = a.in[9] + (size_t)l * 256 * 768; const float* wukv = a.in[10] + (size_t)l * 128 * 1024;
+            const float* wuq = ka->in[9] + (size_t)l * 256 * 768; const float* wukv = ka->in[10] + (size_t)l * 128 * 1024;
             float v[8]; bf16_t* dst;
             if (r < 61440) { const int n = r % 1280, kc = r / 1280; dst = (bf16_t*)(wl + WO_QK) + (size_t)n * 384 + 8 * kc;
 #pragma unroll
@@ -651,25 +684,28 @@
 
 #pragma unroll 1
     for (int l = 0; l < 2; ++l) {
+        KARGS(ka); unsigned char* ws = ka->ws;
         unsigned char* wl = ws + WS_W + (size_t)l * W_LAYER_REAL;
         const bf16_t* Win_t = (const bf16_t*)(wl + WO_IN); const bf16_t* WQK_t = (const bf16_t*)(wl + WO_QK); const bf16_t* WV_t = (const bf16_t*)(wl + WO_V);
         const bf16_t* Wbr_t = (const bf16_t*)(wl + WO_BR); const bf16_t* Wout_t = (const bf16_t*)(wl + WO_OUT); const bf16_t* W1_t = (const bf16_t*)(wl + WO_F1); const bf16_t* W2_t = (const bf16_t*)(wl + WO_F2);
-        const float* xin = (l == 0) ? a.in[0] : a.out;
+        const float* xin = (l == 0) ? ka->in[0] : ka->out;
 #pragma unroll 1
         for (int hf = 0; hf < 2; ++hf) {
             const size_t R0 = (size_t)hf * MH;
-            unsigned char* wsq = a.ws; asm volatile("" : "+s"(wsq));
+            KARGS(ka);
+            unsigned char* wsq = ka->ws; asm volatile("" : "+s"(wsq));
             unsigned* ctl = (unsigned*)(wsq + WS_CTL);
             bf16_t* XN = (bf16_t*)(wsq + WS_XN); bf16_t* CAT = (bf16_t*)(wsq + WS_CAT); bf16_t* KR = (bf16_t*)(wsq + WS_KR); float* CS = (float*)(wsq + WS_CS);
             bf16_t* P = (bf16_t*)(wsq + WS_P); bf16_t* GT = (bf16_t*)(wsq + WS_G); bf16_t* Q = (bf16_t*)(wsq + WS_Q); bf16_t* KN = (bf16_t*)(wsq + WS_KN); bf16_t* VT = (bf16_t*)(wsq + WS_VT);
             bf16_t* Y = (bf16_t*)(wsq + WS_Y); bf16_t* MG = (bf16_t*)(wsq + WS_MG);
-            norm_rows_bf16(xin + R0 * DM, a.in[2] + l * DM, XN, MH, NGW);
+            norm_rows_bf16(xin + R0 * DM, ka->in[2] + l * DM, XN, MH, NGW);
             grid.sync();
             { pg8::Gemm g{XN, Win_t, MH, NIN, DM, DM, DM, 0, 0}; pg8::StaticOrder S; S.init(MH, NIN, G, (int)blockIdx.x);
               pg8::EpiSplit<0, 1> E{P, 4096, 16, GT, 3072};
               pg8::gemm_phase(lds, g, S, E); }
             grid.sync();
-            mla_prep(P, (const int*)a.in[1] + R0, a.in[7] + l * 256, a.in[8] + l * 128, CAT, KR, CS, NGW);
+            mla_prep(P, (const int*)ka->in[1] + R0, ka->in[7] + l * 256, ka->in[8] + l * 128, CAT, KR, CS, NGW);
+            for (int u = blockIdx.x; u < 2048; u += G) hgrn_x_unit(P, ka->in[5], (float*)(wsq + WS_DL), l, u >> 10, (u >> 7) & 7, u & 127, lds);
             grid.sync();
             { pg8::Gemm g{CAT, WQK_t, MH, 1280, 384, 384, 384, 0, 0}; pg8::StaticOrder S; S.init(MH, 1280, G, (int)blockIdx.x);
               pg8::EpiSplit<0, 0> E{Q, 768, 3, KN, 512};
@@ -677,46 +713,55 @@
             { pg8::Gemm g{WV_t, CAT, 512, MH, 384, 384, 384, 0, 0}; pg8::StaticOrder S; S.init(512, MH, G, (int)blockIdx.x);
               pg8::EpiSplit<0, 0> E{VT, MH, 1 << 30, VT, MH};
               pg8::gemm_phase(lds, g, S, E); }
+            if ((int)blockIdx.x >= G - 128) hgrn_scan(P, (const float*)(wsq + WS_DL), (int)blockIdx.x - (G - 128));
             grid.sync();
-            {
-                OPAQUE_TID(tid);
-                unsigned* ctr = ctl + 64 * (l * 2 + hf);
-                LAS int* slot = (LAS int*)(lds + 131072);
-                for (;;) {
-                    if (tid == 0) slot[0] = (int)__hip_atomic_fetch_add(ctr, 1u, __ATOMIC_RELAXED, __HIP_MEMORY_SCOPE_AGENT);
-                    __syncthreads();
-                    const int item = __builtin_amdgcn_readfirstlane(slot[0]);
-                    __syncthreads();
-                    if (item >= 16 + 512 + 512) break;
-                    if (item < 16) hgrn_unit(P, a.in[5], a.in[6] + l * 64, Y, l, item >> 3, item & 7, lds);
-                    else if (item < 16 + 512) { const int k = item - 16; mla_unit(Q, KN, KR, VT, CS, Y, (k & 15) >> 3, k & 7, 31 - (k >> 4), lds); }
-                    else { const int k = item - 528; bandattn_unit(P, a.in[4] + ((size_t)l * 8 + (k & 7)) * 257, Y, (k & 15) >> 3, k & 7, k >> 4, lds); }
-                }
-            }
-            grid.sync();
+#ifndef PROBE_RUN
+#define PROBE_RUN 0
+#endif
+#define PH4_BODY(RUN, CTR) { \
+                OPAQUE_TID(tid); \
+                unsigned* ctr = (CTR); \
+                LAS int* slot = (LAS int*)(lds + 131072); \
+                for (;;) { \
+                    if (tid == 0) slot[0] = (int)__hip_atomic_fetch_add(ctr, 1u, __ATOMIC_RELAXED, __HIP_MEMORY_SCOPE_AGENT); \
+                    __syncthreads(); \
+                    const int item = __builtin_amdgcn_readfirstlane(slot[0]); \
+                    __syncthreads(); \
+                    if (item >= 2048) break; \
+                    if (item < 512) { const int k = item; if ((RUN) & 2) mla_unit(Q, KN, KR, VT, CS, Y, (k & 15) >> 3, k & 7, 31 - (k >> 4), lds); } \
+                    else if (item < 1024) { const int k = item - 512; if ((RUN) & 4) bandattn_unit(P, ka->in[4] + ((size_t)l * 8 + (k & 7)) * 257, Y, (k & 15) >> 3, k & 7, k >> 4, lds); } \
+                    else { const int k = item - 1024; if ((RUN) & 1) hgrn_z_unit(P, ka->in[6] + l * 64, Y, k >> 9, (k >> 6) & 7, k & 63, lds); } \
+                } \
+                grid.sync(); }
+            PH4_BODY(7, ctl + 64 * (l * 2 + hf))
+#if PROBE_RUN
+            PH4_BODY(PROBE_RUN, ctl + 64 * (l * 2 + hf) + 256)
+#endif
             { pg8::Gemm g{Y, Wbr_t, MH, 1024, 512, 1536, 512, (size_t)512 * 2, (size_t)1024 * 512 * 2}; pg8::BranchOrder S{G, (int)blockIdx.x};
               pg8::EpiBranch E{GT, MG};
               pg8::gemm_phase(lds, g, S, E); }
             grid.sync();
             { pg8::Gemm g{MG, Wout_t, MH, DM, DM, DM, DM, 0, 0}; pg8::StaticOrder S; S.init(MH, DM, G, (int)blockIdx.x);
-              pg8::EpiResid E{xin + R0 * DM, a.out + R0 * DM};
+              pg8::EpiResid E{xin + R0 * DM, ka->out + R0 * DM};
               pg8::gemm_phase(lds, g, S, E); }
             grid.sync();
         }
-        unsigned char* wsf = a.ws; asm volatile("" : "+s"(wsf));
+        KARGS(kf); { KArgs ka = kf;
+        unsigned char* wsf = ka->ws; asm volatile("" : "+s"(wsf));
         bf16_t* XN = (bf16_t*)(wsf + WS_XN); bf16_t* HB = (bf16_t*)(wsf + WS_H);
-        norm_rows_bf16(a.out, a.in[13] + l * DM, XN, MTOT, NGW);
+        norm_rows_bf16(ka->out, ka->in[13] + l * DM, XN, MTOT, NGW);
         grid.sync();
         { pg8::Gemm g{XN, W1_t, MTOT, FF, DM, DM, DM, 0, 0}; pg8::StaticOrder S; S.init(MTOT, FF, G, (int)blockIdx.x);
           pg8::EpiSplit<2, 2> E{HB, FF, 1 << 30, HB, FF};
           pg8::gemm_phase(lds, g, S, E); }
         grid.sync();
         { pg8::Gemm g{HB, W2_t, MTOT, DM, FF, FF, FF, 0, 0}; pg8::StaticOrder S; S.init(MTOT, DM, G, (int)blockIdx.x);
-          pg8::EpiResid E{a.out, a.out};
+          pg8::EpiResid E{ka->out, ka->out};
           pg8::gemm_phase(lds, g, S, E); }
-        grid.sync();
-    }
-    norm_rows_f32_inplace(a.out, a.in[16], MTOT, NGW);
+        grid.sync(); }
+    }
+    KARGS(kz);
+    norm_rows_f32_inplace(kz->out, kz->in[16], MTOT, NGW);
 }
 
 extern "C" void kernel_launch(void* const* d_in, const int* in_sizes, int n_in, void* d_out, int out_size, void* d_ws, size_t ws_size, hipStream_t stream) {
```

New measurement: 5.511 ms. 8.1% less time.
